# Kernel optimization log

Measured on AMD Instinct MI355X. Metric: run time of the kernel, lower is better.

Reference implementation:

```python
"""Bidirectional hybrid encoder trunk: DEPTH interleaved pre-norm residual layers.

Layer i uses token mixer (i mod 3): 0 = multi-scale centred pooling mixer (PoolFormer style),
1 = bidirectional chunked gated linear attention (GLA), 2 = grouped-query attention with
per-head q/k RMSNorm and 2-D axial rotary positions, swept in 128-query blocks.
Every branch is Mamba-style gated: a single combined input projection produces the mixer
streams plus a SiLU gate of the branch width that multiplies the mixer output before the
single output projection. Each sub-layer is adaLN-modulated (shift, scale, gate) by a
per-sequence conditioning vector c. A final RMSNorm closes the trunk.

Inputs:  x (BATCH, SEQ, D_MODEL) float32, c (BATCH, D_MODEL) float32, plus weights.
Output:  (BATCH, SEQ, D_MODEL).
"""
import jax, jax.numpy as jnp
from jax import lax

D_MODEL = 2048
BATCH = 4
SEQ = 8192
DEPTH = 4

N_MIXERS = 3
GRID_W = 64
BRANCH_W = D_MODEL
NORM_EPS = 1e-6

POOL_WINDOWS = (2, 4, 8, 16)
N_POOL_GROUPS = 4
POOL_GROUP_DIM = BRANCH_W // N_POOL_GROUPS

GLA_HEADS = 4
GLA_KEY_W = D_MODEL // 2
GLA_VAL_W = BRANCH_W
GLA_DK = GLA_KEY_W // GLA_HEADS
GLA_DV = GLA_VAL_W // GLA_HEADS
GLA_LOWRANK = 16
GLA_TAU = 16.0
GLA_CHUNK = 64

ATTN_HEAD_DIM = 128
ATTN_HEADS = BRANCH_W // ATTN_HEAD_DIM
ATTN_KV_HEADS = 4
ATTN_GROUP = ATTN_HEADS // ATTN_KV_HEADS
ATTN_Q_W = ATTN_HEADS * ATTN_HEAD_DIM
ATTN_KV_W = ATTN_KV_HEADS * ATTN_HEAD_DIM
ATTN_BLOCK = 128
ROPE_AXIS_DIM = ATTN_HEAD_DIM // 2
ROPE_THETA = 10000.0


def rms_norm(x, eps=NORM_EPS):
    xf = x.astype(jnp.float32)
    return (xf * lax.rsqrt(jnp.mean(xf * xf, axis=-1, keepdims=True) + eps)).astype(x.dtype)


def ada_modulation(c, w, b):
    m = jnp.dot(jax.nn.silu(c), w) + b
    shift, scale, gate = jnp.split(m, 3, axis=-1)
    return shift[:, None], scale[:, None], gate[:, None]


def centred_window_mean(u, w):
    """Mean of u over positions [t - w//2, t + w//2 - 1] clipped to the sequence (pad excluded)."""
    T = u.shape[1]
    csum = jnp.cumsum(u.astype(jnp.float32), axis=1)
    P = jnp.concatenate([jnp.zeros_like(csum[:, :1]), csum], axis=1)
    t = jnp.arange(T)
    lo = jnp.maximum(t - w // 2, 0)
    hi = jnp.minimum(t + w // 2, T)
    cnt = (hi - lo).astype(jnp.float32)
    return ((P[:, hi] - P[:, lo]) / cnt[None, :, None]).astype(u.dtype)


def pool_mixer(h, w_in, w_grp, scale, w_out):
    B, T, _ = h.shape
    u, g = jnp.split(h @ w_in, 2, axis=-1)
    ug = u.reshape(B, T, N_POOL_GROUPS, POOL_GROUP_DIM)
    pooled = jnp.stack(
        [centred_window_mean(ug[:, :, i], w) - ug[:, :, i] for i, w in enumerate(POOL_WINDOWS)],
        axis=2)
    y = jnp.einsum('btgc,gcd->btgd', pooled, w_grp).reshape(B, T, BRANCH_W) * scale
    return (y * jax.nn.silu(g)) @ w_out


def gla_chunked_scan(q, k, v, log_a, include_diag):
    """One-direction GLA: S_t = diag(a_t) S_{t-1} + k_t v_t^T, o_t = q_t S_t (inclusive) or
    q_t (S_t - k_t v_t^T) (strict). q,k,log_a: (B,T,H,DK); v: (B,T,H,DV) -> (B,T,H,DV) float32."""
    B, T, H, DK = q.shape
    DV = v.shape[-1]
    nc = T // GLA_CHUNK

    def to_chunks(z):
        return z.astype(jnp.float32).reshape(B, nc, GLA_CHUNK, H, z.shape[-1]).transpose(1, 0, 3, 2, 4)

    qc, kc, vc, ac = to_chunks(q), to_chunks(k), to_chunks(v), to_chunks(log_a)
    mask = jnp.tril(jnp.ones((GLA_CHUNK, GLA_CHUNK), dtype=bool), 0 if include_diag else -1)

    def step(S, inp):
        qi, ki, vi, ai = inp
        b = jnp.cumsum(ai, axis=2)
        o_inter = jnp.einsum('bhcd,bhde->bhce', qi * jnp.exp(b), S)
        diff = b[:, :, :, None, :] - b[:, :, None, :, :]
        decay = jnp.exp(jnp.where(mask[:, :, None], diff, -jnp.inf))
        A = jnp.sum(qi[:, :, :, None, :] * ki[:, :, None, :, :] * decay, axis=-1)
        o_intra = jnp.einsum('bhij,bhje->bhie', A, vi)
        b_last = b[:, :, -1:, :]
        S_new = jnp.exp(b_last[:, :, 0, :])[..., None] * S + jnp.einsum(
            'bhjd,bhje->bhde', ki * jnp.exp(b_last - b), vi)
        return S_new, o_inter + o_intra

    S0 = jnp.zeros((B, H, DK, DV), jnp.float32)
    _, o = lax.scan(step, S0, (qc, kc, vc, ac))
    return o.transpose(1, 0, 3, 2, 4).reshape(B, T, H, DV)


def gla_mixer(h, w_in, fwd_w1, fwd_w2, fwd_b, bwd_w1, bwd_w2, bwd_b, norm_g, w_out):
    B, T, _ = h.shape
    q, k, v, g = jnp.split(h @ w_in, [GLA_KEY_W, 2 * GLA_KEY_W, 2 * GLA_KEY_W + GLA_VAL_W], axis=-1)
    q = (q * GLA_DK ** -0.5).reshape(B, T, GLA_HEADS, GLA_DK)
    k = k.reshape(B, T, GLA_HEADS, GLA_DK)
    v = v.reshape(B, T, GLA_HEADS, GLA_DV)

    def log_decay(w1, w2, b):
        z = ((h @ w1) @ w2 + b).astype(jnp.float32)
        return (jax.nn.log_sigmoid(z) / GLA_TAU).reshape(B, T, GLA_HEADS, GLA_DK)

    rev = lambda z: z[:, ::-1]
    o_fwd = gla_chunked_scan(q, k, v, log_decay(fwd_w1, fwd_w2, fwd_b), include_diag=True)
    o_bwd = rev(gla_chunked_scan(rev(q), rev(k), rev(v), rev(log_decay(bwd_w1, bwd_w2, bwd_b)),
                                 include_diag=False))
    o = (rms_norm(o_fwd + o_bwd) * norm_g).reshape(B, T, GLA_VAL_W).astype(h.dtype)
    return (o * jax.nn.silu(g)) @ w_out


def axial_rope_tables(T):
    rows = T // GRID_W
    t = jnp.arange(T)
    row = (t // GRID_W - rows // 2).astype(jnp.float32)
    col = (t % GRID_W - GRID_W // 2).astype(jnp.float32)
    inv = ROPE_THETA ** (-jnp.arange(0, ROPE_AXIS_DIM, 2, dtype=jnp.float32) / ROPE_AXIS_DIM)
    ang = jnp.concatenate([row[:, None] * inv, col[:, None] * inv], axis=-1)
    return jnp.cos(ang), jnp.sin(ang)


def apply_rope(x, cos, sin):
    """Interleaved-pair rotation; x has the token axis at position 1."""
    shp = (cos.shape[0],) + (1,) * (x.ndim - 3) + (cos.shape[1],)
    cos = cos.reshape(shp).astype(x.dtype)
    sin = sin.reshape(shp).astype(x.dtype)
    xr = x.reshape(x.shape[:-1] + (-1, 2))
    x0, x1 = xr[..., 0], xr[..., 1]
    return jnp.stack([x0 * cos - x1 * sin, x0 * sin + x1 * cos], axis=-1).reshape(x.shape)


def attn_mixer(h, w_in, q_norm_g, k_norm_g, w_out):
    B, T, _ = h.shape
    q, k, v, g = jnp.split(h @ w_in, [ATTN_Q_W, ATTN_Q_W + ATTN_KV_W, ATTN_Q_W + 2 * ATTN_KV_W], axis=-1)
    q = rms_norm(q.reshape(B, T, ATTN_KV_HEADS, ATTN_GROUP, ATTN_HEAD_DIM)) * q_norm_g
    k = rms_norm(k.reshape(B, T, ATTN_KV_HEADS, ATTN_HEAD_DIM)) * k_norm_g
    v = v.reshape(B, T, ATTN_KV_HEADS, ATTN_HEAD_DIM)
    cos, sin = axial_rope_tables(T)
    q = apply_rope(q, cos, sin) * ATTN_HEAD_DIM ** -0.5
    k = apply_rope(k, cos, sin)
    nb = T // ATTN_BLOCK
    qb = q.reshape(B, nb, ATTN_BLOCK, ATTN_KV_HEADS, ATTN_GROUP, ATTN_HEAD_DIM).transpose(1, 0, 2, 3, 4, 5)

    def block(qi):
        s = jnp.einsum('bqkgd,bskd->bkgqs', qi, k, preferred_element_type=jnp.float32)
        p = jax.nn.softmax(s, axis=-1).astype(v.dtype)
        return jnp.einsum('bkgqs,bskd->bqkgd', p, v)

    o = lax.map(block, qb).transpose(1, 0, 2, 3, 4, 5).reshape(B, T, ATTN_Q_W)
    return (o * jax.nn.silu(g)) @ w_out


def setup_inputs(seed: int = 0) -> dict:
    key = jax.random.key(seed)
    ks = iter(jax.random.split(key, 40))
    n_pool = len(range(0, DEPTH, N_MIXERS))
    n_gla = len(range(1, DEPTH, N_MIXERS))
    n_attn = len(range(2, DEPTH, N_MIXERS))
    D = D_MODEL

    def nrm(shape, scale):
        return jax.random.normal(next(ks), shape, jnp.float32) * scale

    def gain(shape):
        return 1.0 + 0.1 * jax.random.normal(next(ks), shape, jnp.float32)

    return {
        "x": nrm((BATCH, SEQ, D), 1.0),
        "c": nrm((BATCH, D), 1.0),
        "w_mod": nrm((DEPTH, D, 3 * D), 0.5 * D ** -0.5),
        "b_mod": nrm((DEPTH, 3 * D), 0.02),
        "pool_w_in": nrm((n_pool, D, 2 * BRANCH_W), D ** -0.5),
        "pool_w_grp": nrm((n_pool, N_POOL_GROUPS, POOL_GROUP_DIM, POOL_GROUP_DIM), POOL_GROUP_DIM ** -0.5),
        "pool_scale": gain((n_pool, BRANCH_W)),
        "pool_w_out": nrm((n_pool, BRANCH_W, D), BRANCH_W ** -0.5),
        "gla_w_in": nrm((n_gla, D, 2 * GLA_KEY_W + 2 * GLA_VAL_W), D ** -0.5),
        "gla_fwd_w1": nrm((n_gla, D, GLA_LOWRANK), D ** -0.5),
        "gla_fwd_w2": nrm((n_gla, GLA_LOWRANK, GLA_KEY_W), GLA_LOWRANK ** -0.5),
        "gla_fwd_b": nrm((n_gla, GLA_KEY_W), 0.1),
        "gla_bwd_w1": nrm((n_gla, D, GLA_LOWRANK), D ** -0.5),
        "gla_bwd_w2": nrm((n_gla, GLA_LOWRANK, GLA_KEY_W), GLA_LOWRANK ** -0.5),
        "gla_bwd_b": nrm((n_gla, GLA_KEY_W), 0.1),
        "gla_norm_g": gain((n_gla, GLA_DV)),
        "gla_w_out": nrm((n_gla, GLA_VAL_W, D), GLA_VAL_W ** -0.5),
        "attn_w_in": nrm((n_attn, D, 2 * ATTN_Q_W + 2 * ATTN_KV_W), D ** -0.5),
        "attn_q_norm_g": gain((n_attn, ATTN_HEAD_DIM)),
        "attn_k_norm_g": gain((n_attn, ATTN_HEAD_DIM)),
        "attn_w_out": nrm((n_attn, ATTN_Q_W, D), ATTN_Q_W ** -0.5),
        "final_norm_g": gain((D,)),
    }


def reference(x, c, w_mod, b_mod, pool_w_in, pool_w_grp, pool_scale, pool_w_out,
              gla_w_in, gla_fwd_w1, gla_fwd_w2, gla_fwd_b, gla_bwd_w1, gla_bwd_w2, gla_bwd_b,
              gla_norm_g, gla_w_out, attn_w_in, attn_q_norm_g, attn_k_norm_g, attn_w_out,
              final_norm_g):
    for i in range(DEPTH):
        shift, scale, gate = ada_modulation(c, w_mod[i], b_mod[i])
        h = rms_norm(x) * (1.0 + scale) + shift
        kind, j = i % N_MIXERS, i // N_MIXERS
        if kind == 0:
            y = pool_mixer(h, pool_w_in[j], pool_w_grp[j], pool_scale[j], pool_w_out[j])
        elif kind == 1:
            y = gla_mixer(h, gla_w_in[j], gla_fwd_w1[j], gla_fwd_w2[j], gla_fwd_b[j],
                          gla_bwd_w1[j], gla_bwd_w2[j], gla_bwd_b[j], gla_norm_g[j], gla_w_out[j])
        else:
            y = attn_mixer(h, attn_w_in[j], attn_q_norm_g[j], attn_k_norm_g[j], attn_w_out[j])
        x = x + gate * y
    return rms_norm(x) * final_norm_g
```

## Files before the change

### kernel.hip

```cpp
#include <hip/hip_runtime.h>
#include <hip/hip_bf16.h>
#include <hip/hip_cooperative_groups.h>
#include <cstdio>
#include <cstdint>
#include <cmath>
namespace cg = cooperative_groups;

constexpr int NB = 4, SEQ = 8192, DM = 2048, MTOK = NB * SEQ;
constexpr float NEPS = 1e-6f;
constexpr size_t MiB = (size_t)1 << 20;
constexpr size_t WS_MOD = 0;
constexpr size_t WS_ROPE = 1 * MiB;
constexpr size_t WS_R = 5 * MiB;
constexpr size_t WS_DL = 9 * MiB;
constexpr size_t WS_W1T = 13 * MiB;
constexpr size_t WS_BAR = 15 * MiB;
constexpr size_t WS_WB = 16 * MiB;
constexpr size_t WS_HB = 52 * MiB;
constexpr size_t WS_PROJ = 180 * MiB;
constexpr size_t WS_QKK = 564 * MiB;
constexpr size_t WS_END = 948 * MiB;

typedef unsigned short bf16_t;
typedef short bf16x8 __attribute__((ext_vector_type(8)));
typedef float f32x4 __attribute__((ext_vector_type(4)));
typedef unsigned u32x4 __attribute__((ext_vector_type(4)));
typedef unsigned u32x2 __attribute__((ext_vector_type(2)));
#define LAS __attribute__((address_space(3)))

typedef float f32x2 __attribute__((ext_vector_type(2)));
typedef __bf16 bf16x2_t __attribute__((ext_vector_type(2)));
__device__ __forceinline__ unsigned cvt_pk_bf16(float lo, float hi) { f32x2 v = {lo, hi}; bf16x2_t b = __builtin_convertvector(v, bf16x2_t); return __builtin_bit_cast(unsigned, b); }
__device__ __forceinline__ float bf_lo(unsigned w) { return __uint_as_float(w << 16); }
__device__ __forceinline__ float bf_hi(unsigned w) { return __uint_as_float(w & 0xffff0000u); }
__device__ __forceinline__ float bf2f(bf16_t b) { return __uint_as_float(((unsigned)b) << 16); }
__device__ __forceinline__ bf16_t f2bf(float f) { unsigned u = __float_as_uint(f); u += 0x7fffu + ((u >> 16) & 1u); return (bf16_t)(u >> 16); }
__device__ __forceinline__ float silu_f(float v) { return v * __builtin_amdgcn_rcpf(1.f + __builtin_amdgcn_exp2f(-1.4426950408889634f * v)); }
__device__ __forceinline__ float wave_sum(float v) {
#pragma unroll
    for (int o = 1; o < 64; o <<= 1) v += __shfl_xor(v, o);
    return v;
}
__device__ __forceinline__ int opaque_tid() { int t; asm volatile("v_mov_b32 %0, %1" : "=v"(t) : "v"((int)threadIdx.x)); return t; }

namespace pg8 {
#define PG8_LAS __attribute__((address_space(3)))
constexpr int BM = 256, BK = 64, HALF = 128, HTB = HALF * BK * 2  , STAGE_BYTES = 8 * HTB, NXCD = 8, WGM = 8;
__host__ __device__ __forceinline__ int lds_byte(int r, int c) { const int st = (r >> 4) * 2 + (c >> 5), rr = r & 15, cc = c & 31, ob = rr * 64 + cc * 2; return st * 1024 + (ob ^ (((ob >> 9) & 1) << 5)); }
__host__ __device__ __forceinline__ void stage_rc(int b, int& R, int& C) { const int st = b / 1024, sb = b % 1024, swz = sb ^ (((sb >> 9) & 1) << 5); R = (st >> 1) * 16 + swz / 64; C = (st & 1) * 32 + (swz % 64) / 2; }
__host__ __device__ __forceinline__ int perm32(int rho) { const int n = rho >> 4, i = rho & 15; return 8 * (i >> 2) + 4 * n + (i & 3); }
struct Unit { int pm, pn; };
struct Gemm { const bf16_t* A; const bf16_t* Bt; int M, N, K, lda, ldb, grp;
    __device__ __forceinline__ const char* aptr(const Unit& u) const { return (const char*)(A + (size_t)u.pm * BM * lda + (grp ? (size_t)(u.pn >> 1) * K : (size_t)0)); }
    __device__ __forceinline__ const char* bptr(const Unit& u) const { return (const char*)(Bt + (size_t)u.pn * BM * ldb); } };
struct StaticOrder {
    int nM, nN, nwg, G, c;
    __host__ __device__ void init(int M, int N, int G_, int c_) { nM = M / BM; nN = N / BM; nwg = nM * nN; G = G_; c = c_; }
    __host__ __device__ bool next(int i, Unit& u) const {
        const long L = (long)i * G + c; if (L >= nwg) return false;
        int wgid = (int)L; { const int q = nwg / NXCD, r = nwg % NXCD, xcd = wgid % NXCD, off = wgid / NXCD; wgid = (xcd < r ? xcd * (q + 1) : r * (q + 1) + (xcd - r) * q) + off; }
        const int nig = WGM * nN, gid = wgid / nig, fm = gid * WGM, gsz = (nM - fm) < WGM ? (nM - fm) : WGM;
        u.pm = fm + ((wgid % nig) % gsz); u.pn = (wgid % nig) / gsz; return true;
    }
    __device__ __forceinline__ void a_ready(const Unit&) const {}
    __device__ __forceinline__ void done(const Unit&) const {}
};
struct EpiStore {
    static constexpr bool PERM = true, AFTER_DRAIN = false;
    bf16_t* O; int ldc;
    __device__ __forceinline__ void operator()(const f32x4 (&acc)[2][2][4][2], const Unit& u, int wr, int wc, int fr, int fq) const {
        const int row0 = u.pm * BM + wr * 64 + fr, col0 = u.pn * BM + wc * 32 + 8 * fq;
#pragma unroll
        for (int ai = 0; ai < 2; ++ai)
#pragma unroll
            for (int m = 0; m < 4; ++m) { bf16_t* rowp = O + (size_t)(row0 + ai * HALF + m * 16) * ldc + col0;
#pragma unroll
                for (int bj = 0; bj < 2; ++bj) { const f32x4 v0 = acc[ai][bj][m][0], v1 = acc[ai][bj][m][1];
                    u32x4 w; w.x = cvt_pk_bf16(v0[0], v0[1]); w.y = cvt_pk_bf16(v0[2], v0[3]); w.z = cvt_pk_bf16(v1[0], v1[1]); w.w = cvt_pk_bf16(v1[2], v1[3]);
                    *(u32x4*)(rowp + bj * HALF) = w; } }
    }
};
struct EpiPool {
    static constexpr bool PERM = true, AFTER_DRAIN = false;
    bf16_t* O; const bf16_t* G; int ldg; const float* scale;
    __device__ __forceinline__ void operator()(const f32x4 (&acc)[2][2][4][2], const Unit& u, int wr, int wc, int fr, int fq) const {
        const int row0 = u.pm * BM + wr * 64 + fr, col0 = u.pn * BM + wc * 32 + 8 * fq;
        f32x4 sv[2][2];
#pragma unroll
        for (int bj = 0; bj < 2; ++bj)
#pragma unroll
            for (int n = 0; n < 2; ++n) sv[bj][n] = *(const f32x4*)(scale + col0 + bj * HALF + 4 * n);
#pragma unroll
        for (int ai = 0; ai < 2; ++ai)
#pragma unroll
            for (int m = 0; m < 4; ++m) { const size_t row = (size_t)(row0 + ai * HALF + m * 16);
#pragma unroll
                for (int bj = 0; bj < 2; ++bj) { const u32x4 gw = *(const u32x4*)(G + row * ldg + col0 + bj * HALF);
                    const f32x4 v0 = acc[ai][bj][m][0] * sv[bj][0], v1 = acc[ai][bj][m][1] * sv[bj][1];
                    u32x4 w;
                    w.x = cvt_pk_bf16(v0[0] * silu_f(bf_lo(gw.x)), v0[1] * silu_f(bf_hi(gw.x))); w.y = cvt_pk_bf16(v0[2] * silu_f(bf_lo(gw.y)), v0[3] * silu_f(bf_hi(gw.y)));
                    w.z = cvt_pk_bf16(v1[0] * silu_f(bf_lo(gw.z)), v1[1] * silu_f(bf_hi(gw.z))); w.w = cvt_pk_bf16(v1[2] * silu_f(bf_lo(gw.w)), v1[3] * silu_f(bf_hi(gw.w)));
                    *(u32x4*)(O + row * 2048 + col0 + bj * HALF) = w; } }
    }
};
struct EpiRes {
    static constexpr bool PERM = false, AFTER_DRAIN = false;
    const float* xi; float* xo; const float* gate;
    __device__ __forceinline__ void operator()(const f32x4 (&acc)[2][2][4][2], const Unit& u, int wr, int wc, int fr, int fq) const {
        const int row0 = u.pm * BM + wr * 64 + fr, col0 = u.pn * BM + wc * 32 + 4 * fq;
        const float* gp = gate + (size_t)((u.pm * BM) / SEQ) * 6144 + col0;
        f32x4 gv[2][2];
#pragma unroll
        for (int bj = 0; bj < 2; ++bj)
#pragma unroll
            for (int n = 0; n < 2; ++n) gv[bj][n] = *(const f32x4*)(gp + bj * HALF + n * 16);
#pragma unroll
        for (int ai = 0; ai < 2; ++ai)
#pragma unroll
            for (int m = 0; m < 4; ++m) { const size_t off = (size_t)(row0 + ai * HALF + m * 16) * 2048 + col0;
#pragma unroll
                for (int bj = 0; bj < 2; ++bj)
#pragma unroll
                    for (int n = 0; n < 2; ++n) { const f32x4 xv = *(const f32x4*)(xi + off + bj * HALF + n * 16);
                        *(f32x4*)(xo + off + bj * HALF + n * 16) = xv + gv[bj][n] * acc[ai][bj][m][n]; }
                asm volatile("" ::: "memory"); }
    }
};
template <class Epi, class Sched>
__device__ __forceinline__ void gemm_phase(PG8_LAS unsigned char* lds, const Gemm g, const Sched& S, const Epi& E) {
    const int tid = opaque_tid(), wid = __builtin_amdgcn_readfirstlane(tid >> 6), lane = tid & 63, wr = wid >> 2, wc = wid & 3, fr = lane & 15, fq = lane >> 4;
    const int K = g.K, nt = K / BK;
    unsigned voffA[2], voffB[2];
#pragma unroll
    for (int i = 0; i < 2; ++i) { int R, C; stage_rc(tid * 16 + i * 8192, R, C); const int Rb = Epi::PERM ? ((R & ~31) + perm32(R & 31)) : R;
        voffA[i] = (unsigned)(R * g.lda + C) * 2u; voffB[i] = (unsigned)(Rb * g.ldb + C) * 2u; }
    const size_t kstep = (size_t)(BK * 2);
    const size_t hstepA = (size_t)HALF * g.lda * 2, hstepB = (size_t)HALF * g.ldb * 2;
    const unsigned ldsw = (unsigned)wid * 1024u;
    const int aoff = lds_byte(wr * 64 + fr, fq * 8), boff = lds_byte(wc * 32 + fr, fq * 8);
#define PG8_SA(b, h) (((b) * 2 + (h)) * HTB)
#define PG8_SB(b, h) ((4 + (b) * 2 + (h)) * HTB)
#define PG8_STAGE(bufoff, gbase, voff) do { _Pragma("unroll") for (int _i = 0; _i < 2; ++_i) \
        __builtin_amdgcn_global_load_lds((const unsigned*)((const char*)(gbase) + (voff)[_i]), (PG8_LAS unsigned*)(lds + (bufoff) + ldsw + _i * 8192), 16, 0, 0); } while (0)
#define PG8_LDA(dst, b, h) do { _Pragma("unroll") for (int m = 0; m < 4; ++m) _Pragma("unroll") for (int k = 0; k < 2; ++k) dst[m][k] = *(const PG8_LAS bf16x8*)(lds + PG8_SA(b, h) + aoff + m * 2048 + k * 1024); } while (0)
#define PG8_LDB(dst, b, h) do { _Pragma("unroll") for (int n = 0; n < 2; ++n) _Pragma("unroll") for (int k = 0; k < 2; ++k) dst[n][k] = *(const PG8_LAS bf16x8*)(lds + PG8_SB(b, h) + boff + n * 2048 + k * 1024); } while (0)
#define PG8_MMA(ai, bj, At, Bt) do { __builtin_amdgcn_s_setprio(1); _Pragma("unroll") for (int m = 0; m < 4; ++m) _Pragma("unroll") for (int n = 0; n < 2; ++n) _Pragma("unroll") for (int k = 0; k < 2; ++k) \
        acc[ai][bj][m][n] = __builtin_amdgcn_mfma_f32_16x16x32_bf16(Bt[n][k], At[m][k], acc[ai][bj][m][n], 0, 0, 0); __builtin_amdgcn_s_setprio(0); } while (0)
#define PG8_WAIT_V(n) asm volatile("s_waitcnt vmcnt(" #n ")" ::: "memory")
#define PG8_WAIT_L(n) asm volatile("s_waitcnt lgkmcnt(" #n ")" ::: "memory")
#define PG8_BAR __builtin_amdgcn_s_barrier()
#define PG8_SCHED __builtin_amdgcn_sched_barrier(0)
    Unit cur, nxt; int ui = 0;
    if (!S.next(0, cur)) return;
    f32x4 acc[2][2][4][2];
#pragma unroll
    for (int a = 0; a < 2; ++a)
#pragma unroll
        for (int b = 0; b < 2; ++b)
#pragma unroll
            for (int m = 0; m < 4; ++m)
#pragma unroll
                for (int n = 0; n < 2; ++n) acc[a][b][m][n] = (f32x4){0.f, 0.f, 0.f, 0.f};
    bf16x8 At[4][2], B0[2][2], B1[2][2];
    const char* cA = g.aptr(cur); const char* cB = g.bptr(cur);
    S.a_ready(cur);
    PG8_STAGE(PG8_SB(0, 0), cB, voffB); PG8_STAGE(PG8_SA(0, 0), cA, voffA); PG8_STAGE(PG8_SB(0, 1), cB + hstepB, voffB); PG8_STAGE(PG8_SA(0, 1), cA + hstepA, voffA);
    if (wr == 1) PG8_BAR;
    PG8_WAIT_V(4); PG8_BAR;
    PG8_STAGE(PG8_SB(1, 0), cB + kstep, voffB); PG8_STAGE(PG8_SA(1, 0), cA + kstep, voffA); PG8_STAGE(PG8_SB(1, 1), cB + hstepB + kstep, voffB);
    PG8_WAIT_V(6); PG8_BAR;
    for (;;) {
        const bool has_next = S.next(ui + 1, nxt);
        const char* nA = has_next ? g.aptr(nxt) : cA; const char* nB = has_next ? g.bptr(nxt) : cB;
        for (int t = 0; t < nt; t += 2) {
            const bool last = (t == nt - 2);
            const char* a1 = cA + (size_t)(t + 1) * kstep;
            const char* a2 = last ? nA : cA + (size_t)(t + 2) * kstep; const char* b2 = last ? nB : cB + (size_t)(t + 2) * kstep;
            const char* a3 = a2 + kstep; const char* b3 = b2 + kstep;
            if (last && has_next) S.a_ready(nxt);
            PG8_LDB(B0, 0, 0); PG8_SCHED; PG8_LDA(At, 0, 0); PG8_STAGE(PG8_SA(1, 1), a1 + hstepA, voffA);
            PG8_WAIT_L(8); PG8_BAR; PG8_WAIT_L(0); PG8_MMA(0, 0, At, B0); PG8_BAR; PG8_SCHED;
            PG8_LDB(B1, 0, 1); PG8_STAGE(PG8_SB(0, 0), b2, voffB);
            PG8_BAR; PG8_WAIT_L(0); PG8_MMA(0, 1, At, B1); PG8_BAR;
            PG8_LDA(At, 0, 1); PG8_STAGE(PG8_SA(0, 0), a2, voffA);
            PG8_BAR; PG8_WAIT_L(0); PG8_MMA(1, 0, At, B0); PG8_BAR; PG8_SCHED;
            PG8_STAGE(PG8_SB(0, 1), b2 + hstepB, voffB);
            PG8_WAIT_V(6); PG8_BAR; PG8_MMA(1, 1, At, B1); PG8_BAR;
            PG8_LDB(B0, 1, 0); PG8_SCHED; PG8_LDA(At, 1, 0); PG8_STAGE(PG8_SA(0, 1), a2 + hstepA, voffA);
            PG8_WAIT_L(8); PG8_BAR; PG8_WAIT_L(0); PG8_MMA(0, 0, At, B0); PG8_BAR; PG8_SCHED;
            PG8_LDB(B1, 1, 1); PG8_STAGE(PG8_SB(1, 0), b3, voffB);
            PG8_BAR; PG8_WAIT_L(0); PG8_MMA(0, 1, At, B1); PG8_BAR;
            PG8_LDA(At, 1, 1); PG8_STAGE(PG8_SA(1, 0), a3, voffA);
            PG8_BAR; PG8_WAIT_L(0); PG8_MMA(1, 0, At, B0); PG8_BAR; PG8_SCHED;
            PG8_STAGE(PG8_SB(1, 1), b3 + hstepB, voffB);
            PG8_WAIT_V(6); PG8_BAR; PG8_MMA(1, 1, At, B1); PG8_BAR;
        }
            if constexpr (!Epi::AFTER_DRAIN) { E(acc, cur, wr, wc, fr, fq); S.done(cur); }
            if (!has_next) break;
#pragma unroll
        for (int a = 0; a < 2; ++a)
#pragma unroll
            for (int b = 0; b < 2; ++b)
#pragma unroll
                for (int m = 0; m < 4; ++m)
#pragma unroll
                    for (int n = 0; n < 2; ++n) acc[a][b][m][n] = (f32x4){0.f, 0.f, 0.f, 0.f};
        cur = nxt; cA = nA; cB = nB; ++ui;
    }
    PG8_WAIT_V(0);
    if (wr == 0) PG8_BAR;
    PG8_BAR;
    if constexpr (Epi::AFTER_DRAIN) { E.fused(acc, cur, wr, wc, fr, fq, lds, wid, lane); S.done(cur); }
#undef PG8_SA
#undef PG8_SB
#undef PG8_STAGE
#undef PG8_LDA
#undef PG8_LDB
#undef PG8_MMA
#undef PG8_WAIT_V
#undef PG8_WAIT_L
#undef PG8_BAR
#undef PG8_SCHED
}
}


namespace attn {
using bf16 = __hip_bfloat16;
constexpr int   D = 128, NW = 8, QBLK = 32, KVBLK = 64;
constexpr float SCALE = 0.088388347648318440f;
constexpr float THR = 8.f;
constexpr int SDEPTH = 1;
constexpr int LDQ = 5120, LDK = 5120, LDO = 2048;
constexpr size_t SHM_V = KVBLK * D * 2, SHM_K = KVBLK * D * 2, SHM_ATTN = 2 * SHM_V + 2 * SHM_K + NW * 64 * 4;
using bf16x8 = __attribute__((ext_vector_type(8))) short;
using s16x4  = __attribute__((ext_vector_type(4))) short;
using f32x16 = __attribute__((ext_vector_type(16))) float;
using f32x8  = __attribute__((ext_vector_type(8))) float;
using u32x4  = __attribute__((ext_vector_type(4))) unsigned;
#define KSWZ(row, colB) ((row) * 256 + ((colB) ^ (((row) & 7) << 4)))
#define SBAR() __builtin_amdgcn_sched_barrier(0)
__device__ __forceinline__ int crow(int r, int hi) { return (r & 3) + 8 * (r >> 2) + 4 * hi; }
__device__ __forceinline__ unsigned cvtpk(float lo, float hi) {
  unsigned r; asm volatile("v_cvt_pk_bf16_f32 %0, %1, %2" : "=v"(r) : "v"(lo), "v"(hi)); return r;
}
template <typename TIn> struct Stage;
template <> struct Stage<bf16>  { using T = bf16x8;
  __device__ static __forceinline__ T ld8(const bf16* p) { return *reinterpret_cast<const bf16x8*>(p); }
  __device__ static __forceinline__ bf16x8 tobf(T x) { return x; } };
template <> struct Stage<float> { using T = f32x8;
  __device__ static __forceinline__ T ld8(const float* p) { return *reinterpret_cast<const f32x8*>(p); }
  __device__ static __forceinline__ bf16x8 tobf(T x) {
    u32x4 w = {cvtpk(x[0], x[1]), cvtpk(x[2], x[3]), cvtpk(x[4], x[5]), cvtpk(x[6], x[7])}; return *reinterpret_cast<bf16x8*>(&w); } };

__device__ __forceinline__ void partialSM(f32x16& p0, f32x16& p1, float& m_reg, float& mn, float& alpha) {
  constexpr float C = SCALE * 1.4426950408889634f;
  float pmax = p0[0]; for (int r = 1; r < 16; ++r) pmax = fmaxf(pmax, p0[r]); for (int r = 0; r < 16; ++r) pmax = fmaxf(pmax, p1[r]);
  { auto rr = __builtin_amdgcn_permlane32_swap(__float_as_uint(pmax), __float_as_uint(pmax), false, false);
    pmax = fmaxf(__uint_as_float(rr[0]), __uint_as_float(rr[1])); }
  if (__builtin_expect(__all(pmax - m_reg <= THR / SCALE), 1)) { mn = m_reg; alpha = 1.f; }
  else { mn = fmaxf(m_reg, pmax); alpha = __builtin_amdgcn_exp2f((m_reg - mn) * C); m_reg = mn; }
  float mnC = -mn * C;
  for (int r = 0; r < 16; ++r) p0[r] = fmaf(p0[r], C, mnC); for (int r = 0; r < 16; ++r) p1[r] = fmaf(p1[r], C, mnC);
  for (int r = 0; r < 16; ++r) p0[r] = __builtin_amdgcn_exp2f(p0[r]);
}
__device__ __forceinline__ void finishSM(f32x16& p0, f32x16& p1, float alpha, float& l_reg, bf16x8& pa0, bf16x8& pa1, bf16x8& pa2, bf16x8& pa3) {
  for (int r = 0; r < 16; ++r) p1[r] = __builtin_amdgcn_exp2f(p1[r]);
  float ps = 0; for (int r = 0; r < 16; ++r) ps += p0[r]; for (int r = 0; r < 16; ++r) ps += p1[r];
  { auto rr = __builtin_amdgcn_permlane32_swap(__float_as_uint(ps), __float_as_uint(ps), false, false);
    ps = __uint_as_float(rr[0]) + __uint_as_float(rr[1]); }
  l_reg = l_reg * alpha + ps;
#define PK4(P, BASE, OUT) do { unsigned a0 = cvtpk(P[BASE + 0], P[BASE + 1]), a1 = cvtpk(P[BASE + 2], P[BASE + 3]);   \
    unsigned b0 = cvtpk(P[BASE + 4], P[BASE + 5]), b1 = cvtpk(P[BASE + 6], P[BASE + 7]);                              \
    auto r0 = __builtin_amdgcn_permlane32_swap(a0, b0, false, false); auto r1 = __builtin_amdgcn_permlane32_swap(a1, b1, false, false); \
    u32x4 w = {r0[0], r1[0], r0[1], r1[1]}; OUT = *reinterpret_cast<bf16x8*>(&w); } while (0)
  PK4(p0, 0, pa0); PK4(p0, 8, pa1); PK4(p1, 0, pa2); PK4(p1, 8, pa3);
#undef PK4
}
__device__ __forceinline__ void qkt(f32x16& p0, f32x16& p1, const bf16* Ks, const bf16x8* qr, int r32, int hi) {
  p0 = f32x16{}; p1 = f32x16{};
  for (int d0 = 0; d0 < 8; ++d0) { int cb = (d0 * 16 + hi * 8) * 2;
    bf16x8 b0 = *reinterpret_cast<const bf16x8*>((const char*)Ks + KSWZ(r32, cb));
    bf16x8 b1 = *reinterpret_cast<const bf16x8*>((const char*)Ks + KSWZ(32 + r32, cb));
    p0 = __builtin_amdgcn_mfma_f32_32x32x16_bf16(b0, qr[d0], p0, 0, 0, 0);
    p1 = __builtin_amdgcn_mfma_f32_32x32x16_bf16(b1, qr[d0], p1, 0, 0, 0); }
}
__device__ __forceinline__ int v_st(int k, int c) { const int kk = (k & ~0xC) | ((k & 4) << 1) | ((k & 8) >> 1); return ((kk >> 3) * 4 + (c >> 5)) * 512 + ((kk & 7) * 32 + (c & 31)) * 2; }
__device__ __forceinline__ int v_rd_base(int lane) { return ((lane & 3) << 3) | (((lane >> 2) & 3) << 6) | (((lane >> 4) & 1) << 5) | (((lane >> 5) & 1) << 8); }
constexpr int v_rd_off(int d0, int ks, int half) { return d0 * 512 + ks * 4096 + half * 2048; }
template <int OFF> __device__ __forceinline__ s16x4 tr_read(int vb) {
  s16x4 r; asm volatile("ds_read_b64_tr_b16 %0, %1 offset:%2" : "=&v"(r) : "v"(vb), "i"(OFF) : "memory"); return r;
}
template <int D0> __device__ __forceinline__ void pv_one(f32x16& od, int vb, bf16x8 pa0, bf16x8 pa1, bf16x8 pa2, bf16x8 pa3) {
  const s16x4 l0 = tr_read<v_rd_off(D0, 0, 0)>(vb), h0 = tr_read<v_rd_off(D0, 0, 1)>(vb), l1 = tr_read<v_rd_off(D0, 1, 0)>(vb), h1 = tr_read<v_rd_off(D0, 1, 1)>(vb);
  const s16x4 l2 = tr_read<v_rd_off(D0, 2, 0)>(vb), h2 = tr_read<v_rd_off(D0, 2, 1)>(vb), l3 = tr_read<v_rd_off(D0, 3, 0)>(vb), h3 = tr_read<v_rd_off(D0, 3, 1)>(vb);
  asm volatile("s_waitcnt lgkmcnt(0)" ::: "memory"); SBAR();
#define PK(L, H) (bf16x8){L[0], L[1], L[2], L[3], H[0], H[1], H[2], H[3]}
  od = __builtin_amdgcn_mfma_f32_32x32x16_bf16(pa0, PK(l0, h0), od, 0, 0, 0);
  od = __builtin_amdgcn_mfma_f32_32x32x16_bf16(pa1, PK(l1, h1), od, 0, 0, 0);
  od = __builtin_amdgcn_mfma_f32_32x32x16_bf16(pa2, PK(l2, h2), od, 0, 0, 0);
  od = __builtin_amdgcn_mfma_f32_32x32x16_bf16(pa3, PK(l3, h3), od, 0, 0, 0);
#undef PK
}
__device__ __forceinline__ void pv_d0(f32x16* o, int vb, bf16x8 pa0, bf16x8 pa1, bf16x8 pa2, bf16x8 pa3) {
  pv_one<0>(o[0], vb, pa0, pa1, pa2, pa3); pv_one<1>(o[1], vb, pa0, pa1, pa2, pa3); pv_one<2>(o[2], vb, pa0, pa1, pa2, pa3); pv_one<3>(o[3], vb, pa0, pa1, pa2, pa3);
}

template <typename TQ>
__device__ __forceinline__ void attn_dense_body(const TQ* __restrict__ Qb, const bf16* __restrict__ Kh, const bf16* __restrict__ Vh,
                                                const unsigned short* __restrict__ Gb, unsigned short* __restrict__ Ob, int seq, char* lds) {
  using St = Stage<bf16>; using SQ = Stage<TQ>;
  const int tid = opaque_tid(), wid = tid >> 6, lane = tid & 63, r32 = lane & 31, hi = lane >> 5;
  bf16* V_lds = (bf16*)lds; bf16* K_lds = (bf16*)(lds + 2 * SHM_V);
  float* ws = (float*)(lds + 2 * SHM_V + 2 * SHM_K) + wid * 64; float* li_l = ws; float* al_l = ws + 32;
  float m_reg = -1e30f, l_reg = 0; f32x16 o[4] = {}; bf16x8 qr[8];
  const TQ* Qw = Qb + (long)(wid * QBLK + r32) * LDQ + hi * 8;
#pragma unroll
  for (int d0 = 0; d0 < 8; ++d0) qr[d0] = SQ::tobf(SQ::ld8(Qw + d0 * 16));
  const int sr = tid >> 4, sc = (tid & 15) * 8, vst0 = v_st(sr, sc), vst1 = v_st(32 + sr, sc);
  const int vb0 = (int)(uintptr_t)V_lds + v_rd_base(lane);
  struct { typename St::T vs0, vs1, ks0, ks1; } sr_[SDEPTH];
#define SLOAD(i, k0) do { sr_[i].vs0 = St::ld8(&Vh[(long)((k0) + sr) * LDK + sc]); sr_[i].vs1 = St::ld8(&Vh[(long)((k0) + 32 + sr) * LDK + sc]); \
    sr_[i].ks0 = St::ld8(&Kh[(long)((k0) + sr) * LDK + sc]); sr_[i].ks1 = St::ld8(&Kh[(long)((k0) + 32 + sr) * LDK + sc]); } while (0)
#define SWRITE(b, i) do { *(bf16x8*)((char*)V_lds + (b) * SHM_V + vst0) = St::tobf(sr_[i].vs0);          \
    *(bf16x8*)((char*)V_lds + (b) * SHM_V + vst1) = St::tobf(sr_[i].vs1); int kc = sc * 2;               \
    *(bf16x8*)((char*)K_lds + (b) * SHM_K + KSWZ(sr, kc)) = St::tobf(sr_[i].ks0);                       \
    *(bf16x8*)((char*)K_lds + (b) * SHM_K + KSWZ(32 + sr, kc)) = St::tobf(sr_[i].ks1); } while (0)
#define SWAIT() do { if constexpr (SDEPTH == 2) asm volatile("s_waitcnt vmcnt(4)" ::: "memory"); else asm volatile("s_waitcnt vmcnt(0)" ::: "memory"); } while (0)
#define RESC(a) do { if (__any((a) < 1.f)) { if (hi == 0) al_l[r32] = (a); asm volatile("s_waitcnt lgkmcnt(0)" ::: "memory"); \
    for (int d = 0; d < 4; ++d) for (int r = 0; r < 16; ++r) o[d][r] *= al_l[crow(r, hi)]; } } while (0)
  f32x16 pA0, pA1, pB0, pB1; float mnA, mnB, alA, alB; bf16x8 pa0, pa1, pa2, pa3; const int NT = seq / KVBLK;
  constexpr int SE = 0, SO = SDEPTH - 1;
  SLOAD(SE, 0); asm volatile("s_waitcnt vmcnt(0)" ::: "memory"); SWRITE(0, SE); __syncthreads();
  qkt(pA0, pA1, K_lds, qr, r32, hi); partialSM(pA0, pA1, m_reg, mnA, alA);
  SLOAD(SO, KVBLK); if constexpr (SDEPTH == 2) { if (2 < NT) SLOAD(SE, 2 * KVBLK); }
  SWAIT(); SWRITE(1, SO); __syncthreads();
  for (int j = 1; j + 1 < NT; j += 2) {
    SBAR(); qkt(pB0, pB1, (bf16*)((char*)K_lds + SHM_K), qr, r32, hi);
    finishSM(pA0, pA1, alA, l_reg, pa0, pa1, pa2, pa3); SBAR();
    SLOAD(SO, (j + SDEPTH) * KVBLK); SBAR();
    pv_d0(o, vb0, pa0, pa1, pa2, pa3); partialSM(pB0, pB1, m_reg, mnB, alB);
    __syncthreads(); SWAIT(); SWRITE(0, SE);
    RESC(alB); __syncthreads();
    SBAR(); qkt(pA0, pA1, K_lds, qr, r32, hi);
    finishSM(pB0, pB1, alB, l_reg, pa0, pa1, pa2, pa3); SBAR();
    if (SDEPTH == 1 || j + 3 < NT) SLOAD(SE, (j + 1 + SDEPTH) * KVBLK); SBAR();
    pv_d0(o, vb0 + (int)SHM_V, pa0, pa1, pa2, pa3); partialSM(pA0, pA1, m_reg, mnA, alA);
    __syncthreads(); SWAIT(); SWRITE(1, SO);
    RESC(alA); __syncthreads();
  }
  SBAR(); qkt(pB0, pB1, (bf16*)((char*)K_lds + SHM_K), qr, r32, hi);
  finishSM(pA0, pA1, alA, l_reg, pa0, pa1, pa2, pa3); SBAR();
  pv_d0(o, vb0, pa0, pa1, pa2, pa3); partialSM(pB0, pB1, m_reg, mnB, alB);
  __syncthreads(); RESC(alB);
  finishSM(pB0, pB1, alB, l_reg, pa0, pa1, pa2, pa3); SBAR();
  pv_d0(o, vb0 + (int)SHM_V, pa0, pa1, pa2, pa3);
  if (hi == 0) li_l[r32] = l_reg; asm volatile("s_waitcnt lgkmcnt(0)" ::: "memory");
  float rli[16];
#pragma unroll
  for (int r = 0; r < 16; ++r) rli[r] = __builtin_amdgcn_rcpf(li_l[crow(r, hi)]);
  unsigned short* Ow = Ob + (long)(wid * QBLK) * LDO + r32; const unsigned short* Gw = Gb + (long)(wid * QBLK) * LDQ + r32;
#pragma unroll
  for (int r = 0; r < 16; ++r) { const int orow = crow(r, hi);
    const unsigned short* gp = Gw + (long)orow * LDQ; unsigned short* op = Ow + (long)orow * LDO;
    float gv[4];
#pragma unroll
    for (int d0 = 0; d0 < 4; ++d0) gv[d0] = __uint_as_float(((unsigned)gp[d0 * 32]) << 16);
#pragma unroll
    for (int d0 = 0; d0 < 4; ++d0) {
      const float sg = gv[d0] * __builtin_amdgcn_rcpf(1.f + __builtin_amdgcn_exp2f(-1.4426950408889634f * gv[d0]));
      const float val = o[d0][r] * rli[r] * sg; unsigned u = __float_as_uint(val); u += 0x7fffu + ((u >> 16) & 1u);
      op[d0 * 32] = (unsigned short)(u >> 16); }
    asm volatile("" ::: "memory"); }
#undef SLOAD
#undef SWRITE
#undef SWAIT
#undef RESC
}
}

struct Args {
    const float *x, *c, *w_mod, *b_mod, *pool_w_in, *pool_w_grp, *pool_scale, *pool_w_out;
    const float *gla_w_in, *gla_fwd_w1, *gla_fwd_w2, *gla_fwd_b, *gla_bwd_w1, *gla_bwd_w2, *gla_bwd_b, *gla_norm_g, *gla_w_out;
    const float *attn_w_in, *attn_qg, *attn_kg, *attn_w_out, *final_g;
    float* out; unsigned char* ws;
};
#define LDS_WAIT() asm volatile("s_waitcnt lgkmcnt(0)" ::: "memory")

__device__ __forceinline__ void transpose_item(const float* W, int K, int N, bf16_t* WT, int row_off, LAS float* scr, int item, int lane) {
    const int nblk = N / 32, kb = item / nblk, nb = item % nblk, k0 = 64 * kb, n0 = 32 * nb;
#pragma unroll 8
    for (int i = 0; i < 32; ++i) { const int kk = 2 * i + (lane >> 5); scr[kk * 33 + (lane & 31)] = W[(size_t)(k0 + kk) * N + n0 + (lane & 31)]; }
    LDS_WAIT();
    const int c = lane & 7;
#pragma unroll
    for (int j = 0; j < 4; ++j) { const int n = (lane >> 3) + 8 * j; const LAS float* s = scr + (8 * c) * 33 + n;
        u32x4 o; o.x = cvt_pk_bf16(s[0 * 33], s[1 * 33]); o.y = cvt_pk_bf16(s[2 * 33], s[3 * 33]); o.z = cvt_pk_bf16(s[4 * 33], s[5 * 33]); o.w = cvt_pk_bf16(s[6 * 33], s[7 * 33]);
        *(u32x4*)(WT + (size_t)(row_off + n0 + n) * K + k0 + 8 * c) = o; }
    LDS_WAIT();
}
__device__ __forceinline__ void phase_weights(const Args& a, int L, LAS unsigned char* lds) {
    const int tid_ = opaque_tid(), lane = tid_ & 63, wave = __builtin_amdgcn_readfirstlane(tid_ >> 6), gw = blockIdx.x * 8 + wave, NGW = gridDim.x * 8; (void)wave; (void)gw; (void)NGW; (void)lane;
    LAS float* scr = (LAS float*)(lds + wave * 8704);
    bf16_t* WB = (bf16_t*)(a.ws + WS_WB); bf16_t* WBG = (bf16_t*)(a.ws + WS_WB + 16 * MiB); bf16_t* WBO = (bf16_t*)(a.ws + WS_WB + 24 * MiB);
    const int kind = L % 3, j = L / 3;
    if (kind == 0) {
        const float* win = a.pool_w_in + (size_t)j * 2048 * 4096; const float* wgrp = a.pool_w_grp + (size_t)j * 4 * 512 * 512; const float* wout = a.pool_w_out + (size_t)j * 2048 * 2048;
        constexpr int I_IN = 32 * 128, I_G = 8 * 16, I_OUT = 32 * 64;
        for (int it = gw; it < I_IN + 4 * I_G + I_OUT; it += NGW) {
            int r = it;
            if (r < I_IN) { transpose_item(win, 2048, 4096, WB, 0, scr, r, lane); continue; } r -= I_IN;
            if (r < 4 * I_G) { const int g = r / I_G; transpose_item(wgrp + (size_t)g * 512 * 512, 512, 512, WBG, g * 512, scr, r % I_G, lane); continue; } r -= 4 * I_G;
            transpose_item(wout, 2048, 2048, WBO, 0, scr, r, lane);
        }
    } else if (kind == 1) {
        constexpr int I_IN = 32 * 192, I_OUT = 32 * 64;
        for (int it = gw; it < I_IN + I_OUT; it += NGW) {
            int r = it;
            if (r < I_IN) { transpose_item(a.gla_w_in, 2048, 6144, WB, 0, scr, r, lane); continue; } r -= I_IN;
            transpose_item(a.gla_w_out, 2048, 2048, WBO, 0, scr, r, lane);
        }
        bf16_t* W1T = (bf16_t*)(a.ws + WS_W1T);
        for (int i = gw * 64 + lane; i < 32 * 2048; i += NGW * 64) { const int n = i >> 11, k = i & 2047;
            W1T[i] = f2bf(n < 16 ? a.gla_fwd_w1[k * 16 + n] : a.gla_bwd_w1[k * 16 + n - 16]); }
    } else {
        constexpr int I_IN = 32 * 160, I_OUT = 32 * 64;
        for (int it = gw; it < I_IN + I_OUT; it += NGW) {
            int r = it;
            if (r < I_IN) { transpose_item(a.attn_w_in, 2048, 5120, WB, 0, scr, r, lane); continue; } r -= I_IN;
            transpose_item(a.attn_w_out, 2048, 2048, WBO, 0, scr, r, lane);
        }
    }
}
__device__ __forceinline__ void phase_norm_mod(const float* x, const float* modL, bf16_t* hb) {
    const int tid_ = opaque_tid(), lane = tid_ & 63, wave = __builtin_amdgcn_readfirstlane(tid_ >> 6), gw = blockIdx.x * 8 + wave, NGW = gridDim.x * 8; (void)wave; (void)gw; (void)NGW; (void)lane;
    for (int m = gw; m < MTOK; m += NGW) {
        const f32x4* xr = (const f32x4*)(x + (size_t)m * DM) + lane;
        f32x4 v[8]; float s = 0.f;
#pragma unroll
        for (int j = 0; j < 8; ++j) { v[j] = xr[64 * j]; s += (v[j].x * v[j].x + v[j].y * v[j].y) + (v[j].z * v[j].z + v[j].w * v[j].w); }
        const float rstd = __builtin_amdgcn_rsqf(wave_sum(s) * (1.f / DM) + NEPS);
        const float* mp = modL + (size_t)(m / SEQ) * 6144;
        u32x2* o8 = (u32x2*)(hb + (size_t)m * DM) + lane;
#pragma unroll
        for (int j = 0; j < 8; ++j) { const f32x4 sh = *((const f32x4*)mp + lane + 64 * j), sc = *((const f32x4*)(mp + 2048) + lane + 64 * j);
            const f32x4 h = v[j] * rstd * (sc + 1.f) + sh; u32x2 w; w.x = cvt_pk_bf16(h.x, h.y); w.y = cvt_pk_bf16(h.z, h.w); o8[64 * j] = w; }
    }
}
__device__ __forceinline__ void phase_final_norm(float* x, const float* g) {
    const int tid_ = opaque_tid(), lane = tid_ & 63, wave = __builtin_amdgcn_readfirstlane(tid_ >> 6), gw = blockIdx.x * 8 + wave, NGW = gridDim.x * 8; (void)wave; (void)gw; (void)NGW; (void)lane;
    for (int m = gw; m < MTOK; m += NGW) {
        f32x4* xr = (f32x4*)(x + (size_t)m * DM) + lane;
        f32x4 v[8]; float s = 0.f;
#pragma unroll
        for (int j = 0; j < 8; ++j) { v[j] = xr[64 * j]; s += (v[j].x * v[j].x + v[j].y * v[j].y) + (v[j].z * v[j].z + v[j].w * v[j].w); }
        const float rstd = __builtin_amdgcn_rsqf(wave_sum(s) * (1.f / DM) + NEPS);
#pragma unroll
        for (int j = 0; j < 8; ++j) { const f32x4 gg = *((const f32x4*)g + lane + 64 * j); xr[64 * j] = v[j] * rstd * gg; }
    }
}
__device__ __forceinline__ void phase_mod(const Args& a, LAS unsigned char* lds, float* mod) {
    LAS float* sc = (LAS float*)lds; LAS float* part = (LAS float*)(lds + 32768);
    const int tid = opaque_tid();
    if ((int)blockIdx.x >= 192) return;
    for (int i = tid; i < 8192; i += 512) sc[i] = silu_f(a.c[i]);
    __syncthreads();
    for (int item = blockIdx.x; item < 192; item += gridDim.x) {
        const int layer = item / 48, n0 = (item % 48) * 128, ks = tid >> 5, cq = tid & 31;
        f32x4 acc[4];
#pragma unroll
        for (int b = 0; b < 4; ++b) acc[b] = (f32x4){0.f, 0.f, 0.f, 0.f};
        const float* wp = a.w_mod + ((size_t)layer * 2048 + ks * 128) * 6144 + n0 + cq * 4;
#pragma unroll 8
        for (int k = 0; k < 128; ++k) { const f32x4 w = *(const f32x4*)(wp + (size_t)k * 6144); const int kk = ks * 128 + k;
#pragma unroll
            for (int b = 0; b < 4; ++b) acc[b] += w * sc[b * 2048 + kk]; }
#pragma unroll
        for (int b = 0; b < 4; ++b) *(LAS f32x4*)(part + (ks * 4 + b) * 128 + cq * 4) = acc[b];
        __syncthreads();
        { const int b = tid >> 7, col = tid & 127; float s = a.b_mod[layer * 6144 + n0 + col];
#pragma unroll
          for (int q = 0; q < 16; ++q) s += part[(q * 4 + b) * 128 + col];
          mod[(size_t)(layer * 4 + b) * 6144 + n0 + col] = s; }
        __syncthreads();
    }
}
__device__ __forceinline__ void phase_rope_table(float* rc, float* rs) {
    for (int idx = blockIdx.x * 512 + opaque_tid(); idx < SEQ * 64; idx += gridDim.x * 512) {
        const int t = idx >> 6, i = idx & 63;
        const float pos = (i < 32) ? (float)((t >> 6) - 64) : (float)((t & 63) - 32);
        const float inv = __builtin_amdgcn_exp2f(-(float)(i & 31) * 0.41524101186092029f);
        const float ang = pos * inv;
        const double xd = (double)ang; const double n = __builtin_rint(xd * 0.63661977236758134); const float rf = (float)(xd - n * 1.5707963267948966);
        const int q = ((int)n) & 3; const float r2 = rf * rf;
        const float sn = rf + rf * r2 * (-1.6666667e-1f + r2 * (8.3333333e-3f + r2 * (-1.9841270e-4f + r2 * 2.7557319e-6f)));
        const float cs = 1.f + r2 * (-0.5f + r2 * (4.1666667e-2f + r2 * (-1.3888889e-3f + r2 * (2.4801587e-5f + r2 * -2.7557319e-7f))));
        const float co = (q == 0) ? cs : (q == 1) ? -sn : (q == 2) ? -cs : sn;
        const float si = (q == 0) ? sn : (q == 1) ? cs : (q == 2) ? -sn : -cs;
        rc[idx] = co; rs[idx] = si;
    }
}
__device__ __forceinline__ void phase_pool(const bf16_t* proj  , bf16_t* pooled) {
    const int tid_ = opaque_tid(), lane = tid_ & 63, wave = __builtin_amdgcn_readfirstlane(tid_ >> 6), gw = blockIdx.x * 8 + wave, NGW = gridDim.x * 8; (void)wave; (void)gw; (void)NGW; (void)lane;
    for (int m = gw; m < MTOK; m += NGW) {
        const int t = m & (SEQ - 1); const bf16_t* base = proj + (size_t)(m - t) * 4096;
#pragma unroll
        for (int j = 0; j < 4; ++j) {
            const int half = 1 << j, lo = (t - half) > 0 ? (t - half) : 0, hi = (t + half) < SEQ ? (t + half) : SEQ, c = (j * 64 + lane) * 8;
            float s[8];
#pragma unroll
            for (int q = 0; q < 8; ++q) s[q] = 0.f;
            for (int r = lo; r < hi; ++r) { const u32x4 w = *(const u32x4*)(base + (size_t)r * 4096 + c);
                s[0] += bf_lo(w.x); s[1] += bf_hi(w.x); s[2] += bf_lo(w.y); s[3] += bf_hi(w.y); s[4] += bf_lo(w.z); s[5] += bf_hi(w.z); s[6] += bf_lo(w.w); s[7] += bf_hi(w.w); }
            const u32x4 u = *(const u32x4*)(base + (size_t)t * 4096 + c); const float ic = 1.f / (float)(hi - lo);
            u32x4 o; o.x = cvt_pk_bf16(s[0] * ic - bf_lo(u.x), s[1] * ic - bf_hi(u.x)); o.y = cvt_pk_bf16(s[2] * ic - bf_lo(u.y), s[3] * ic - bf_hi(u.y));
            o.z = cvt_pk_bf16(s[4] * ic - bf_lo(u.z), s[5] * ic - bf_hi(u.z)); o.w = cvt_pk_bf16(s[6] * ic - bf_lo(u.w), s[7] * ic - bf_hi(u.w));
            *(u32x4*)(pooled + (size_t)m * 2048 + c) = o;
        }
    }
}
__device__ __forceinline__ void phase_qknorm_rope(bf16_t* proj, const float* qg, const float* kg, const float* rc, const float* rs) {
    const int tid_ = opaque_tid(), lane = tid_ & 63, wave = __builtin_amdgcn_readfirstlane(tid_ >> 6), gw = blockIdx.x * 8 + wave, NGW = gridDim.x * 8; (void)wave; (void)gw; (void)NGW; (void)lane;
    const float q0 = qg[2 * lane], q1 = qg[2 * lane + 1], k0 = kg[2 * lane], k1 = kg[2 * lane + 1];
    for (int m = gw; m < MTOK; m += NGW) {
        const int t = m & (SEQ - 1); const float co = rc[t * 64 + lane], si = rs[t * 64 + lane];
        unsigned* row = (unsigned*)(proj + (size_t)m * 5120) + lane;
        unsigned w[20];
#pragma unroll
        for (int h = 0; h < 20; ++h) w[h] = row[h * 64];
#pragma unroll
        for (int h = 0; h < 20; ++h) {
            const float x0 = bf_lo(w[h]), x1 = bf_hi(w[h]);
            const float rstd = __builtin_amdgcn_rsqf(wave_sum(x0 * x0 + x1 * x1) * (1.f / 128.f) + NEPS);
            const float y0 = x0 * rstd * (h < 16 ? q0 : k0), y1 = x1 * rstd * (h < 16 ? q1 : k1);
            row[h * 64] = cvt_pk_bf16(y0 * co - y1 * si, y0 * si + y1 * co);
        }
    }
}

__device__ __forceinline__ f32x4 mfma16(bf16x8 x, bf16x8 y, f32x4 acc) { return __builtin_amdgcn_mfma_f32_16x16x32_bf16(x, y, acc, 0, 0, 0); }

__device__ __forceinline__ void phase_gla_lowrank(const bf16_t* hb, const bf16_t* w1t, float* R) {
    const int tid_ = opaque_tid(), lane = tid_ & 63, wave = __builtin_amdgcn_readfirstlane(tid_ >> 6), gw = blockIdx.x * 8 + wave, NGW = gridDim.x * 8; (void)wave; (void)gw; (void)NGW; (void)lane;
    const int fr = lane & 15, fq = lane >> 4;
    for (int u = gw; u < MTOK / 16; u += NGW) {
        const bf16_t* ap = hb + (size_t)(u * 16 + fr) * 2048 + fq * 8; const bf16_t* wp = w1t + (size_t)fr * 2048 + fq * 8;
        f32x4 acc0 = (f32x4){0.f, 0.f, 0.f, 0.f}, acc1 = acc0;
#pragma unroll 8
        for (int ks = 0; ks < 64; ++ks) { const bf16x8 av = *(const bf16x8*)(ap + ks * 32);
            acc0 = mfma16(*(const bf16x8*)(wp + ks * 32), av, acc0); acc1 = mfma16(*(const bf16x8*)(wp + 16 * 2048 + ks * 32), av, acc1); }
        float* rp = R + (size_t)(u * 16 + fr) * 32 + 4 * fq;
        *(f32x4*)rp = acc0; *(f32x4*)(rp + 16) = acc1;
    }
}
__device__ __forceinline__ void phase_gla_prep(const Args& a, LAS unsigned char* lds) {
    LAS float* rl = (LAS float*)lds;
    const int tid = opaque_tid(), dir = __builtin_amdgcn_readfirstlane(tid >> 8), d = tid & 255;
    const bf16_t* proj = (const bf16_t*)(a.ws + WS_PROJ); const float* R = (const float*)(a.ws + WS_R); float* DL = (float*)(a.ws + WS_DL);
    bf16_t* QT = (bf16_t*)(a.ws + WS_QKK) + (size_t)dir * MTOK * 1024; bf16_t* KT = (bf16_t*)(a.ws + WS_QKK + 128 * MiB) + (size_t)dir * MTOK * 1024;
    bf16_t* KH = (bf16_t*)(a.ws + WS_QKK + 256 * MiB);
    const float* w2 = dir ? a.gla_bwd_w2 : a.gla_fwd_w2; const float* bs = dir ? a.gla_bwd_b : a.gla_fwd_b;
    for (int u = blockIdx.x; u < 2048; u += gridDim.x) {
        const int b = u >> 9, cc = (u >> 2) & 127, h = u & 3, col = h * 256 + d; const size_t tok0 = (size_t)b * SEQ + cc * 64;
        *(LAS f32x4*)(rl + tid * 4) = *(const f32x4*)(R + tok0 * 32 + tid * 4);
        float w2c[16];
#pragma unroll
        for (int c = 0; c < 16; ++c) w2c[c] = w2[c * 1024 + col];
        const float bias = bs[col];
        __syncthreads();
        float bb[64]; float run = 0.f;
#pragma unroll
        for (int i = 0; i < 64; ++i) { const int t = dir ? 63 - i : i; float z = bias;
#pragma unroll
            for (int c4 = 0; c4 < 4; ++c4) { const f32x4 rv = *(const LAS f32x4*)(rl + t * 32 + dir * 16 + c4 * 4);
                z += rv.x * w2c[c4 * 4] + rv.y * w2c[c4 * 4 + 1] + rv.z * w2c[c4 * 4 + 2] + rv.w * w2c[c4 * 4 + 3]; }
            const float ls = fminf(z, 0.f) - __logf(1.f + __expf(-fabsf(z)));
            run += ls * 0.0625f; bb[i] = run; }
        const float blast = run;
        bf16_t* khp = KH + ((((size_t)dir * 4 + b) * 128 + cc) * 4 + h) * (256 * 64) + (size_t)d * 64;
#pragma unroll
        for (int gi = 0; gi < 8; ++gi) {
            float kh[8];
#pragma unroll
            for (int q = 0; q < 8; ++q) { const int i = gi * 8 + q, t = dir ? 63 - i : i;
                const float qv = bf2f(proj[(tok0 + t) * 6144 + col]), kv = bf2f(proj[(tok0 + t) * 6144 + 1024 + col]);
                QT[(tok0 + t) * 1024 + col] = f2bf(qv * 0.0625f * __expf(bb[i])); KT[(tok0 + t) * 1024 + col] = f2bf(kv * __expf(-bb[i]));
                kh[q] = kv * __expf(blast - bb[i]); }
            u32x4 o;
            if (dir) { o.x = cvt_pk_bf16(kh[7], kh[6]); o.y = cvt_pk_bf16(kh[5], kh[4]); o.z = cvt_pk_bf16(kh[3], kh[2]); o.w = cvt_pk_bf16(kh[1], kh[0]); }
            else     { o.x = cvt_pk_bf16(kh[0], kh[1]); o.y = cvt_pk_bf16(kh[2], kh[3]); o.z = cvt_pk_bf16(kh[4], kh[5]); o.w = cvt_pk_bf16(kh[6], kh[7]); }
            *(u32x4*)(khp + (dir ? 56 - gi * 8 : gi * 8)) = o;
        }
        DL[(((size_t)dir * 4 + b) * 128 + cc) * 1024 + col] = __expf(blast);
        __syncthreads();
    }
}
constexpr int SC_PQ = 528, SC_PS = 144;
constexpr int SC_QT = 0, SC_KT = SC_QT + 64 * SC_PQ, SC_KH = SC_KT + 64 * SC_PQ, SC_VT = SC_KH + 256 * SC_PS, SC_ST = SC_VT + 64 * SC_PS, SC_AM = SC_ST + 64 * SC_PQ, SC_DL = SC_AM + 64 * SC_PS, SC_END = SC_DL + 1024;
__device__ __forceinline__ bf16x8 frag(const LAS unsigned char* base, int pitch, int row, int ks, int fq) { return *(const LAS bf16x8*)(base + row * pitch + ks * 64 + fq * 16); }
__device__ __forceinline__ void phase_gla_scan(const Args& a, LAS unsigned char* lds) {
    const int tid = opaque_tid(), wave = __builtin_amdgcn_readfirstlane(tid >> 6), lane = tid & 63, fr = lane & 15, fq = lane >> 4;
    const bf16_t* proj = (const bf16_t*)(a.ws + WS_PROJ); const float* DLg = (const float*)(a.ws + WS_DL);
    for (int item = blockIdx.x; item < 256; item += gridDim.x) {
        const int xcd = item & 7, jj = item >> 3, bhd = xcd * 4 + (jj >> 3), es = jj & 7, b = bhd >> 3, h = (bhd >> 1) & 3, dir = bhd & 1;
        const bf16_t* QT = (const bf16_t*)(a.ws + WS_QKK) + (size_t)dir * MTOK * 1024 + h * 256;
        const bf16_t* KT = (const bf16_t*)(a.ws + WS_QKK + 128 * MiB) + (size_t)dir * MTOK * 1024 + h * 256;
        const bf16_t* KH = (const bf16_t*)(a.ws + WS_QKK + 256 * MiB);
        const bf16_t* V = proj + 2048 + h * 512 + es * 64;
        bf16_t* O = dir ? ((bf16_t*)(a.ws + WS_PROJ) + h * 512 + es * 64) : ((bf16_t*)(a.ws + WS_HB) + h * 512 + es * 64); const int ldo = dir ? 6144 : 2048;
        for (int i = tid; i < 64 * SC_PQ / 16; i += 512) *(LAS u32x4*)(lds + SC_ST + i * 16) = (u32x4){0u, 0u, 0u, 0u};
        f32x4 S[2][4];
#pragma unroll
        for (int i = 0; i < 2; ++i)
#pragma unroll
            for (int j = 0; j < 4; ++j) S[i][j] = (f32x4){0.f, 0.f, 0.f, 0.f};
        u32x4 rq[4], rk[4], rkh[4], rv; f32x4 rdl = (f32x4){0.f, 0.f, 0.f, 0.f};
#define SC_LOAD(c) do { const int cc_ = dir ? 127 - (c) : (c); const size_t tok0_ = (size_t)b * SEQ + cc_ * 64; \
        _Pragma("unroll") for (int i_ = 0; i_ < 4; ++i_) { const int idx_ = tid + 512 * i_; rq[i_] = *(const u32x4*)(QT + (tok0_ + (idx_ >> 5)) * 1024 + (idx_ & 31) * 8); rk[i_] = *(const u32x4*)(KT + (tok0_ + (idx_ >> 5)) * 1024 + (idx_ & 31) * 8); } \
        const bf16_t* khc_ = KH + ((((size_t)dir * 4 + b) * 128 + cc_) * 4 + h) * (256 * 64); \
        _Pragma("unroll") for (int i_ = 0; i_ < 4; ++i_) rkh[i_] = *(const u32x4*)(khc_ + (size_t)(tid + 512 * i_) * 8); \
        rv = *(const u32x4*)(V + (tok0_ + (tid >> 3)) * 6144 + (tid & 7) * 8); \
        if (tid < 64) rdl = *(const f32x4*)(DLg + (((size_t)dir * 4 + b) * 128 + cc_) * 1024 + h * 256 + tid * 4); } while (0)
        SC_LOAD(0);
        for (int c = 0; c < 128; ++c) {
            const int cc = dir ? 127 - c : c; const size_t tok0 = (size_t)b * SEQ + cc * 64;
#pragma unroll
            for (int i = 0; i < 4; ++i) { const int idx = tid + 512 * i; *(LAS u32x4*)(lds + SC_QT + (idx >> 5) * SC_PQ + (idx & 31) * 16) = rq[i]; *(LAS u32x4*)(lds + SC_KT + (idx >> 5) * SC_PQ + (idx & 31) * 16) = rk[i];
                *(LAS u32x4*)(lds + SC_KH + (idx >> 3) * SC_PS + (idx & 7) * 16) = rkh[i]; }
            { LAS bf16_t* vt = (LAS bf16_t*)(lds + SC_VT) + ((tid & 7) * 8) * (SC_PS / 2) + (tid >> 3);
              vt[0 * (SC_PS / 2)] = (bf16_t)(rv.x & 0xffffu); vt[1 * (SC_PS / 2)] = (bf16_t)(rv.x >> 16); vt[2 * (SC_PS / 2)] = (bf16_t)(rv.y & 0xffffu); vt[3 * (SC_PS / 2)] = (bf16_t)(rv.y >> 16);
              vt[4 * (SC_PS / 2)] = (bf16_t)(rv.z & 0xffffu); vt[5 * (SC_PS / 2)] = (bf16_t)(rv.z >> 16); vt[6 * (SC_PS / 2)] = (bf16_t)(rv.w & 0xffffu); vt[7 * (SC_PS / 2)] = (bf16_t)(rv.w >> 16); }
            if (tid < 64) *(LAS f32x4*)(lds + SC_DL + tid * 16) = rdl;
            __syncthreads();
            if (c + 1 < 128) SC_LOAD(c + 1);
            const int it = wave >> 1, et0 = (wave & 1) * 2;
            f32x4 oacc[2], am[2];
#pragma unroll
            for (int n = 0; n < 2; ++n) { oacc[n] = (f32x4){0.f, 0.f, 0.f, 0.f}; am[n] = (f32x4){0.f, 0.f, 0.f, 0.f}; }
#pragma unroll
            for (int ks = 0; ks < 8; ++ks) { const bf16x8 fqt = frag(lds + SC_QT, SC_PQ, it * 16 + fr, ks, fq);
#pragma unroll
                for (int n = 0; n < 2; ++n) { oacc[n] = mfma16(frag(lds + SC_ST, SC_PQ, (et0 + n) * 16 + fr, ks, fq), fqt, oacc[n]);
                                              am[n] = mfma16(frag(lds + SC_KT, SC_PQ, (et0 + n) * 16 + fr, ks, fq), fqt, am[n]); } }
#pragma unroll
            for (int n = 0; n < 2; ++n) { const int i = it * 16 + fr, j0 = (et0 + n) * 16 + 4 * fq; float v[4];
#pragma unroll
                for (int r = 0; r < 4; ++r) { const int j = j0 + r; const bool keep = dir ? (j > i) : (j <= i); v[r] = keep ? am[n][r] : 0.f; }
                u32x2 w; w.x = cvt_pk_bf16(v[0], v[1]); w.y = cvt_pk_bf16(v[2], v[3]); *(LAS u32x2*)(lds + SC_AM + i * SC_PS + j0 * 2) = w; }
            __syncthreads();
#pragma unroll
            for (int ks = 0; ks < 2; ++ks) { const bf16x8 fa = frag(lds + SC_AM, SC_PS, it * 16 + fr, ks, fq);
#pragma unroll
                for (int n = 0; n < 2; ++n) oacc[n] = mfma16(frag(lds + SC_VT, SC_PS, (et0 + n) * 16 + fr, ks, fq), fa, oacc[n]); }
#pragma unroll
            for (int n = 0; n < 2; ++n) { u32x2 w; w.x = cvt_pk_bf16(oacc[n][0], oacc[n][1]); w.y = cvt_pk_bf16(oacc[n][2], oacc[n][3]);
                *(u32x2*)(O + (tok0 + it * 16 + fr) * ldo + (et0 + n) * 16 + 4 * fq) = w; }
#pragma unroll
            for (int i = 0; i < 2; ++i) { const f32x4 dl4 = *(const LAS f32x4*)(lds + SC_DL + ((wave * 2 + i) * 16 + 4 * fq) * 4);
#pragma unroll
                for (int j = 0; j < 4; ++j) S[i][j] *= dl4; }
#pragma unroll
            for (int ks = 0; ks < 2; ++ks) {
                bf16x8 fv[4];
#pragma unroll
                for (int j = 0; j < 4; ++j) fv[j] = frag(lds + SC_VT, SC_PS, j * 16 + fr, ks, fq);
#pragma unroll
                for (int i = 0; i < 2; ++i) { const bf16x8 fk = frag(lds + SC_KH, SC_PS, (wave * 2 + i) * 16 + fr, ks, fq);
#pragma unroll
                    for (int j = 0; j < 4; ++j) S[i][j] = mfma16(fk, fv[j], S[i][j]); } }
            __syncthreads();
#pragma unroll
            for (int i = 0; i < 2; ++i)
#pragma unroll
                for (int j = 0; j < 4; ++j) { u32x2 w; w.x = cvt_pk_bf16(S[i][j][0], S[i][j][1]); w.y = cvt_pk_bf16(S[i][j][2], S[i][j][3]);
                    *(LAS u32x2*)(lds + SC_ST + (j * 16 + fr) * SC_PQ + ((wave * 2 + i) * 16 + 4 * fq) * 2) = w; }
        }
        __syncthreads();
#undef SC_LOAD
    }
}
__device__ __forceinline__ void phase_gla_post(bf16_t* hb, const bf16_t* proj, const float* ng) {
    const int tid_ = opaque_tid(), lane = tid_ & 63, wave = __builtin_amdgcn_readfirstlane(tid_ >> 6), gw = blockIdx.x * 8 + wave, NGW = gridDim.x * 8; (void)wave; (void)gw; (void)NGW; (void)lane;
    float g8[8];
#pragma unroll
    for (int q = 0; q < 8; ++q) g8[q] = ng[lane * 8 + q];
    for (int m = gw; m < MTOK; m += NGW) {
#pragma unroll
        for (int hh = 0; hh < 4; ++hh) { const int c = hh * 512 + lane * 8;
            const u32x4 wf = *(const u32x4*)(hb + (size_t)m * 2048 + c), wb = *(const u32x4*)(proj + (size_t)m * 6144 + c), wg = *(const u32x4*)(proj + (size_t)m * 6144 + 4096 + c);
            float o[8] = {bf_lo(wf.x) + bf_lo(wb.x), bf_hi(wf.x) + bf_hi(wb.x), bf_lo(wf.y) + bf_lo(wb.y), bf_hi(wf.y) + bf_hi(wb.y), bf_lo(wf.z) + bf_lo(wb.z), bf_hi(wf.z) + bf_hi(wb.z), bf_lo(wf.w) + bf_lo(wb.w), bf_hi(wf.w) + bf_hi(wb.w)};
            const float g[8] = {bf_lo(wg.x), bf_hi(wg.x), bf_lo(wg.y), bf_hi(wg.y), bf_lo(wg.z), bf_hi(wg.z), bf_lo(wg.w), bf_hi(wg.w)};
            float s = 0.f;
#pragma unroll
            for (int q = 0; q < 8; ++q) s += o[q] * o[q];
            const float rstd = __builtin_amdgcn_rsqf(wave_sum(s) * (1.f / 512.f) + NEPS);
#pragma unroll
            for (int q = 0; q < 8; ++q) o[q] = o[q] * rstd * g8[q] * silu_f(g[q]);
            u32x4 w; w.x = cvt_pk_bf16(o[0], o[1]); w.y = cvt_pk_bf16(o[2], o[3]); w.z = cvt_pk_bf16(o[4], o[5]); w.w = cvt_pk_bf16(o[6], o[7]);
            *(u32x4*)(hb + (size_t)m * 2048 + c) = w; }
    }
}

#define RLX_AGENT __ATOMIC_RELAXED, __HIP_MEMORY_SCOPE_AGENT
#define XB_TMO      128
#define XB_XCNT(j)  (256  + 64 * (j))
#define XB_XSUB(j)  (1280 + 64 * (j))
#define XB_XGEN(j)  (2304 + 64 * (j))
#define XB_TOP      3328
#define XB_TOPGEN   3392
#define XCD_BAR_WORDS 3456
#define XB_SPIN_CAP (1u << 18)

__device__ __forceinline__ unsigned xb_ld(unsigned* p)              { return __hip_atomic_load(p, __ATOMIC_RELAXED, __HIP_MEMORY_SCOPE_AGENT); }
__device__ __forceinline__ unsigned xb_add(unsigned* p, unsigned v) { return __hip_atomic_fetch_add(p, v, __ATOMIC_RELAXED, __HIP_MEMORY_SCOPE_AGENT); }
__device__ __forceinline__ unsigned xb_xcc_id() { return (unsigned)__builtin_amdgcn_s_getreg((3 << 11) | 20) & 0xFu; }
#define XB_SPIN(cond, bar) do { unsigned _sp = 0; while (cond) { __builtin_amdgcn_s_sleep(1); \
    if ((++_sp & 255u) == 0u) { if (xb_ld(&(bar)[XB_TMO])) break; if (_sp > XB_SPIN_CAP) { atomicAdd(&(bar)[XB_TMO], 1u); break; } } } } while (0)

struct XcdBarrier {
    unsigned* bar; unsigned x;
    volatile LAS unsigned* st;
};

__device__ __forceinline__ XcdBarrier xcd_barrier_post(unsigned* bar, volatile LAS unsigned* st) {
    XcdBarrier b; b.bar = bar; b.x = xb_xcc_id(); b.st = st;
    if (threadIdx.x == 0) (void)xb_add(&bar[XB_XCNT(b.x)], 1u);
    return b;
}
__device__ __forceinline__ void xcd_barrier_complete(unsigned* bar, unsigned x, unsigned& nloc, unsigned& nx) {
    const unsigned G = gridDim.x * gridDim.y * gridDim.z;
    unsigned sum, cnt, mine, sp = 0u;
    for (;;) {
        sum = 0u; cnt = 0u; mine = 0u;
#pragma unroll
        for (unsigned j = 0; j < 16; ++j) { const unsigned c = xb_ld(&bar[XB_XCNT(j)]); sum += c; cnt += (c > 0u) ? 1u : 0u; mine = (j == x) ? c : mine; }
        if (sum == G) break;
        __builtin_amdgcn_s_sleep(1);
        if ((++sp & 255u) == 0u) { if (xb_ld(&bar[XB_TMO])) break; if (sp > XB_SPIN_CAP) { atomicAdd(&bar[XB_TMO], 1u); break; } }
    }
    nloc = mine > 0u ? mine : 1u; nx = cnt > 0u ? cnt : 1u;
}

__device__ __forceinline__ void xcd_barrier(const XcdBarrier& b) {
    asm volatile("s_waitcnt vmcnt(0)" ::: "memory");
    __syncthreads();
    if (threadIdx.x == 0) {
        unsigned* bar = b.bar;
        __builtin_amdgcn_s_waitcnt(0);
        unsigned nloc = b.st[0], nx = b.st[1];
        if (nloc == 0u) { xcd_barrier_complete(bar, b.x, nloc, nx); b.st[0] = nloc; b.st[1] = nx; }
        const unsigned old = xb_add(&bar[XB_XSUB(b.x)], 1u);
        const unsigned gen = old / nloc;
        if (old + 1u == (gen + 1u) * nloc) {
            __builtin_amdgcn_fence(__ATOMIC_RELEASE, "agent");
            asm volatile("s_waitcnt vmcnt(0)" ::: "memory");
            const unsigned og = xb_add(&bar[XB_TOP], 1u);
            const unsigned tg = og / nx;
            if (og + 1u == (tg + 1u) * nx) xb_add(&bar[XB_TOPGEN], 1u);
            else XB_SPIN(xb_ld(&bar[XB_TOPGEN]) == tg, bar);
            __builtin_amdgcn_fence(__ATOMIC_ACQUIRE, "agent");
            xb_add(&bar[XB_XGEN(b.x)], 1u);
            asm volatile("s_waitcnt vmcnt(0)" ::: "memory");
        } else {
            XB_SPIN(xb_ld(&bar[XB_XGEN(b.x)]) == gen, bar);
            __builtin_amdgcn_fence(__ATOMIC_ACQUIRE, "agent");
            asm volatile("s_waitcnt vmcnt(0)" ::: "memory");
        }
    }
    __syncthreads();
}


constexpr int LDS_BYTES = 160 * 1024;
static_assert(SC_END <= LDS_BYTES - 64 && (int)attn::SHM_ATTN <= LDS_BYTES && pg8::STAGE_BYTES <= LDS_BYTES, "LDS map");

#define CG_SYNC() do { asm volatile("s_waitcnt vmcnt(0) lgkmcnt(0)" ::: "memory"); grid.sync(); __builtin_amdgcn_fence(__ATOMIC_ACQUIRE, "agent"); asm volatile("s_waitcnt vmcnt(0)" ::: "memory"); } while (0)
#define GRID_SYNC() xcd_barrier(xbar)
__global__ void __launch_bounds__(512, 2) fwd_megakernel(Args a) {
    extern __shared__ __attribute__((aligned(16))) unsigned char lds_raw[];
    LAS unsigned char* lds = (LAS unsigned char*)lds_raw;
    cg::grid_group grid = cg::this_grid();
    if (threadIdx.x < 16) ((LAS unsigned*)(lds + LDS_BYTES - 64))[threadIdx.x] = 0u;
    __syncthreads();
    XcdBarrier xbar = xcd_barrier_post((unsigned*)(a.ws + WS_BAR), (volatile LAS unsigned*)(lds + LDS_BYTES - 64));
    const int G = gridDim.x;
    float* mod = (float*)(a.ws + WS_MOD); float* rc = (float*)(a.ws + WS_ROPE); float* rs = rc + SEQ * 64;
    bf16_t* WB = (bf16_t*)(a.ws + WS_WB); bf16_t* WBG = (bf16_t*)(a.ws + WS_WB + 16 * MiB); bf16_t* WBO = (bf16_t*)(a.ws + WS_WB + 24 * MiB);
    bf16_t* HB = (bf16_t*)(a.ws + WS_HB); bf16_t* PROJ = (bf16_t*)(a.ws + WS_PROJ); bf16_t* YB = (bf16_t*)(a.ws + WS_QKK);

    phase_mod(a, lds, mod);
    __syncthreads();
    phase_rope_table(rc, rs);
    phase_weights(a, 0, lds);
    CG_SYNC();

#ifndef NLAYERS
#define NLAYERS 4
#endif
#ifndef REP_ATTN
#define REP_ATTN 1
#endif
#ifndef REP_SCAN
#define REP_SCAN 1
#endif
#ifndef REP_PREP
#define REP_PREP 1
#endif
#ifndef REP_GEMM0
#define REP_GEMM0 1
#endif
#ifndef REP_POOL
#define REP_POOL 1
#endif
#ifndef REP_SYNC
#define REP_SYNC 0
#endif
#ifndef REP_GRP
#define REP_GRP 1
#endif
#ifndef REP_OUT0
#define REP_OUT0 1
#endif
#ifndef REP_NORM
#define REP_NORM 1
#endif
    for (int rep = 0; rep < REP_SYNC; ++rep) GRID_SYNC();
    for (int L = 0; L < NLAYERS; ++L) {
        const int kind = L % 3, j = L / 3;
        const float* xin = (L == 0) ? a.x : a.out;
        const float* modL = mod + (size_t)L * 4 * 6144;
        if (L > 0) phase_weights(a, L, lds);
        for (int rep = 0; rep < REP_NORM; ++rep) {
        phase_norm_mod(xin, modL, HB);
        GRID_SYNC(); }
        if (kind == 0) {
            for (int rep = 0; rep < REP_GEMM0; ++rep) {
            { pg8::Gemm g{HB, WB, MTOK, 4096, 2048, 2048, 2048, 0}; pg8::StaticOrder S; S.init(MTOK, 4096, G, (int)blockIdx.x);
              pg8::EpiStore E{PROJ, 4096}; pg8::gemm_phase<pg8::EpiStore, pg8::StaticOrder>(lds, g, S, E); }
            GRID_SYNC(); }
            for (int rep = 0; rep < REP_POOL; ++rep) {
            phase_pool(PROJ, HB);
            GRID_SYNC(); }
            for (int rep = 0; rep < REP_GRP; ++rep) {
            { pg8::Gemm g{HB, WBG, MTOK, 2048, 512, 2048, 512, 1}; pg8::StaticOrder S; S.init(MTOK, 2048, G, (int)blockIdx.x);
              pg8::EpiPool E{YB, PROJ + 2048, 4096, a.pool_scale + (size_t)j * 2048}; pg8::gemm_phase<pg8::EpiPool, pg8::StaticOrder>(lds, g, S, E); }
            GRID_SYNC(); }
            for (int rep = 0; rep < (L == 0 ? REP_OUT0 : 1); ++rep) {
            { pg8::Gemm g{YB, WBO, MTOK, 2048, 2048, 2048, 2048, 0}; pg8::StaticOrder S; S.init(MTOK, 2048, G, (int)blockIdx.x);
              pg8::EpiRes E{xin, a.out, modL + 4096}; pg8::gemm_phase<pg8::EpiRes, pg8::StaticOrder>(lds, g, S, E); }
            GRID_SYNC(); }
        } else if (kind == 1) {
            phase_gla_lowrank(HB, (const bf16_t*)(a.ws + WS_W1T), (float*)(a.ws + WS_R));
            { pg8::Gemm g{HB, WB, MTOK, 6144, 2048, 2048, 2048, 0}; pg8::StaticOrder S; S.init(MTOK, 6144, G, (int)blockIdx.x);
              pg8::EpiStore E{PROJ, 6144}; pg8::gemm_phase<pg8::EpiStore, pg8::StaticOrder>(lds, g, S, E); }
            GRID_SYNC();
            for (int rep = 0; rep < REP_PREP; ++rep) {
            phase_gla_prep(a, lds);
            GRID_SYNC(); }
            for (int rep = 0; rep < REP_SCAN; ++rep) {
            phase_gla_scan(a, lds);
            GRID_SYNC(); }
            phase_gla_post(HB, PROJ, a.gla_norm_g);
            GRID_SYNC();
            { pg8::Gemm g{HB, WBO, MTOK, 2048, 2048, 2048, 2048, 0}; pg8::StaticOrder S; S.init(MTOK, 2048, G, (int)blockIdx.x);
              pg8::EpiRes E{xin, a.out, modL + 4096}; pg8::gemm_phase<pg8::EpiRes, pg8::StaticOrder>(lds, g, S, E); }
            GRID_SYNC();
        } else {
            { pg8::Gemm g{HB, WB, MTOK, 5120, 2048, 2048, 2048, 0}; pg8::StaticOrder S; S.init(MTOK, 5120, G, (int)blockIdx.x);
              pg8::EpiStore E{PROJ, 5120}; pg8::gemm_phase<pg8::EpiStore, pg8::StaticOrder>(lds, g, S, E); }
            GRID_SYNC();
            phase_qknorm_rope(PROJ, a.attn_qg, a.attn_kg, rc, rs);
            GRID_SYNC();
            for (int rep = 0; rep < REP_ATTN; ++rep) {
            for (int u = blockIdx.x; u < 2048; u += G) {
                const int bk = u >> 7, b = bk >> 2, kvh = bk & 3, hq = kvh * 4 + ((u >> 5) & 3), qb = u & 31;
                const size_t row0 = (size_t)b * SEQ + qb * 256;
                attn::attn_dense_body<attn::bf16>((const attn::bf16*)(PROJ + row0 * 5120 + hq * 128), (const attn::bf16*)(PROJ + (size_t)b * SEQ * 5120 + 2048 + kvh * 128),
                    (const attn::bf16*)(PROJ + (size_t)b * SEQ * 5120 + 2560 + kvh * 128), PROJ + row0 * 5120 + 3072 + hq * 128, YB + row0 * 2048 + hq * 128, SEQ, (char*)lds_raw);
                __syncthreads();
            }
            GRID_SYNC(); }
            { pg8::Gemm g{YB, WBO, MTOK, 2048, 2048, 2048, 2048, 0}; pg8::StaticOrder S; S.init(MTOK, 2048, G, (int)blockIdx.x);
              pg8::EpiRes E{xin, a.out, modL + 4096}; pg8::gemm_phase<pg8::EpiRes, pg8::StaticOrder>(lds, g, S, E); }
            GRID_SYNC();
        }
    }
    phase_final_norm(a.out, a.final_g);
}

extern "C" void kernel_launch(void* const* d_in, const int* in_sizes, int n_in, void* d_out, int out_size, void* d_ws, size_t ws_size, hipStream_t stream) {
    static int grid = 0;
    if (grid == 0) {
        if (n_in != 22 || in_sizes[0] != MTOK * DM || out_size != MTOK * DM || ws_size < WS_END) {
            fprintf(stderr, "kernel_launch: unexpected shapes: n_in %d in0 %d out %d ws %zu (need %zu)\n", n_in, n_in > 0 ? in_sizes[0] : -1, out_size, ws_size, (size_t)WS_END); grid = -1; return; }
        int dev = 0, cus = 0, per_cu = 0;
        hipGetDevice(&dev); hipDeviceGetAttribute(&cus, hipDeviceAttributeMultiprocessorCount, dev);
        if (hipFuncSetAttribute((const void*)fwd_megakernel, hipFuncAttributeMaxDynamicSharedMemorySize, LDS_BYTES) != hipSuccess) { fprintf(stderr, "kernel_launch: hipFuncSetAttribute failed\n"); grid = -1; return; }
        if (hipOccupancyMaxActiveBlocksPerMultiprocessor(&per_cu, (const void*)fwd_megakernel, 512, LDS_BYTES) != hipSuccess || per_cu < 1) { fprintf(stderr, "kernel_launch: occupancy query gave %d\n", per_cu); per_cu = 1; }
        (void)hipGetLastError();
        grid = cus;
        fprintf(stderr, "kernel_launch: cus %d per_cu %d grid %d\n", cus, per_cu, grid);
    }
    if (grid < 0) return;
    Args a{};
    const float** p = (const float**)&a;
    for (int i = 0; i < 22; ++i) p[i] = (const float*)d_in[i];
    a.out = (float*)d_out; a.ws = (unsigned char*)d_ws;
    if (hipMemsetAsync((char*)d_ws + WS_BAR, 0, 16384, stream) != hipSuccess) { fprintf(stderr, "kernel_launch: memset of the barrier words failed\n"); return; }
    void* args[] = {&a};
    hipError_t e = hipLaunchCooperativeKernel((const void*)fwd_megakernel, dim3(grid), dim3(512), args, LDS_BYTES, stream);
    if (e != hipSuccess) fprintf(stderr, "kernel_launch: cooperative launch failed: %s (grid %d)\n", hipGetErrorString(e), grid);
}
```

Baseline: 8.891 ms.

## Batch row loads in norm phases, sliding-window pool, LDS-staged GLA prep

The norm, final-norm, qk-norm/rope and GLA post phases now have each wave load two rows before computing, so more memory requests are in flight. The pooling phase replaces the per-token window re-summation with a running sliding-window sum over 64-token runs. The GLA prep stages q/k tiles in LDS with coalesced 16-byte global loads and stores, and precomputes exp of the decay once per position. It also adds repeat macros meant for profiling. The cost is more register pressure and extra LDS barriers, and the running sum can pick up small rounding drift.

```diff
diff --git a/kernel.hip b/kernel.hip
--- a/kernel.hip
+++ b/kernel.hip
@@ -433,30 +433,46 @@
     }
 }
 __device__ __forceinline__ void phase_norm_mod(const float* x, const float* modL, bf16_t* hb) {
-    const int tid_ = opaque_tid(), lane = tid_ & 63, wave = __builtin_amdgcn_readfirstlane(tid_ >> 6), gw = blockIdx.x * 8 + wave, NGW = gridDim.x * 8; (void)wave; (void)gw; (void)NGW; (void)lane;
-    for (int m = gw; m < MTOK; m += NGW) {
-        const f32x4* xr = (const f32x4*)(x + (size_t)m * DM) + lane;
-        f32x4 v[8]; float s = 0.f;
-#pragma unroll
-        for (int j = 0; j < 8; ++j) { v[j] = xr[64 * j]; s += (v[j].x * v[j].x + v[j].y * v[j].y) + (v[j].z * v[j].z + v[j].w * v[j].w); }
-        const float rstd = __builtin_amdgcn_rsqf(wave_sum(s) * (1.f / DM) + NEPS);
-        const float* mp = modL + (size_t)(m / SEQ) * 6144;
-        u32x2* o8 = (u32x2*)(hb + (size_t)m * DM) + lane;
-#pragma unroll
-        for (int j = 0; j < 8; ++j) { const f32x4 sh = *((const f32x4*)mp + lane + 64 * j), sc = *((const f32x4*)(mp + 2048) + lane + 64 * j);
-            const f32x4 h = v[j] * rstd * (sc + 1.f) + sh; u32x2 w; w.x = cvt_pk_bf16(h.x, h.y); w.y = cvt_pk_bf16(h.z, h.w); o8[64 * j] = w; }
+    const int tid_ = opaque_tid(), lane = tid_ & 63, wave = __builtin_amdgcn_readfirstlane(tid_ >> 6), gw = blockIdx.x * 8 + wave, NGW = gridDim.x * 8;
+    for (int m = gw; m < MTOK; m += 2 * NGW) {
+        f32x4 v[2][8]; float s[2];
+#pragma unroll
+        for (int r = 0; r < 2; ++r) { const f32x4* xr = (const f32x4*)(x + (size_t)(m + r * NGW) * DM) + lane;
+#pragma unroll
+            for (int j = 0; j < 8; ++j) v[r][j] = xr[64 * j]; }
+#pragma unroll
+        for (int r = 0; r < 2; ++r) { float t = 0.f;
+#pragma unroll
+            for (int j = 0; j < 8; ++j) t += (v[r][j].x * v[r][j].x + v[r][j].y * v[r][j].y) + (v[r][j].z * v[r][j].z + v[r][j].w * v[r][j].w);
+            s[r] = t; }
+#pragma unroll
+        for (int r = 0; r < 2; ++r) { const int mm = m + r * NGW;
+            const float rstd = __builtin_amdgcn_rsqf(wave_sum(s[r]) * (1.f / DM) + NEPS);
+            const float* mp = modL + (size_t)(mm / SEQ) * 6144;
+            u32x2* o8 = (u32x2*)(hb + (size_t)mm * DM) + lane;
+#pragma unroll
+            for (int j = 0; j < 8; ++j) { const f32x4 sh = *((const f32x4*)mp + lane + 64 * j), sc = *((const f32x4*)(mp + 2048) + lane + 64 * j);
+                const f32x4 h = v[r][j] * rstd * (sc + 1.f) + sh; u32x2 w; w.x = cvt_pk_bf16(h.x, h.y); w.y = cvt_pk_bf16(h.z, h.w); o8[64 * j] = w; } }
     }
 }
 __device__ __forceinline__ void phase_final_norm(float* x, const float* g) {
-    const int tid_ = opaque_tid(), lane = tid_ & 63, wave = __builtin_amdgcn_readfirstlane(tid_ >> 6), gw = blockIdx.x * 8 + wave, NGW = gridDim.x * 8; (void)wave; (void)gw; (void)NGW; (void)lane;
-    for (int m = gw; m < MTOK; m += NGW) {
-        f32x4* xr = (f32x4*)(x + (size_t)m * DM) + lane;
-        f32x4 v[8]; float s = 0.f;
-#pragma unroll
-        for (int j = 0; j < 8; ++j) { v[j] = xr[64 * j]; s += (v[j].x * v[j].x + v[j].y * v[j].y) + (v[j].z * v[j].z + v[j].w * v[j].w); }
-        const float rstd = __builtin_amdgcn_rsqf(wave_sum(s) * (1.f / DM) + NEPS);
-#pragma unroll
-        for (int j = 0; j < 8; ++j) { const f32x4 gg = *((const f32x4*)g + lane + 64 * j); xr[64 * j] = v[j] * rstd * gg; }
+    const int tid_ = opaque_tid(), lane = tid_ & 63, wave = __builtin_amdgcn_readfirstlane(tid_ >> 6), gw = blockIdx.x * 8 + wave, NGW = gridDim.x * 8;
+    for (int m = gw; m < MTOK; m += 2 * NGW) {
+        f32x4 v[2][8]; float s[2];
+#pragma unroll
+        for (int r = 0; r < 2; ++r) { const f32x4* xr = (const f32x4*)(x + (size_t)(m + r * NGW) * DM) + lane;
+#pragma unroll
+            for (int j = 0; j < 8; ++j) v[r][j] = xr[64 * j]; }
+#pragma unroll
+        for (int r = 0; r < 2; ++r) { float t = 0.f;
+#pragma unroll
+            for (int j = 0; j < 8; ++j) t += (v[r][j].x * v[r][j].x + v[r][j].y * v[r][j].y) + (v[r][j].z * v[r][j].z + v[r][j].w * v[r][j].w);
+            s[r] = t; }
+#pragma unroll
+        for (int r = 0; r < 2; ++r) { f32x4* xr = (f32x4*)(x + (size_t)(m + r * NGW) * DM) + lane;
+            const float rstd = __builtin_amdgcn_rsqf(wave_sum(s[r]) * (1.f / DM) + NEPS);
+#pragma unroll
+            for (int j = 0; j < 8; ++j) { const f32x4 gg = *((const f32x4*)g + lane + 64 * j); xr[64 * j] = v[r][j] * rstd * gg; } }
     }
 }
 __device__ __forceinline__ void phase_mod(const Args& a, LAS unsigned char* lds, float* mod) {
@@ -500,41 +516,51 @@
         rc[idx] = co; rs[idx] = si;
     }
 }
+__device__ __forceinline__ void acc8(float (&s)[8], const u32x4 w, const float f) {
+    s[0] += f * bf_lo(w.x); s[1] += f * bf_hi(w.x); s[2] += f * bf_lo(w.y); s[3] += f * bf_hi(w.y); s[4] += f * bf_lo(w.z); s[5] += f * bf_hi(w.z); s[6] += f * bf_lo(w.w); s[7] += f * bf_hi(w.w); }
 __device__ __forceinline__ void phase_pool(const bf16_t* proj  , bf16_t* pooled) {
-    const int tid_ = opaque_tid(), lane = tid_ & 63, wave = __builtin_amdgcn_readfirstlane(tid_ >> 6), gw = blockIdx.x * 8 + wave, NGW = gridDim.x * 8; (void)wave; (void)gw; (void)NGW; (void)lane;
-    for (int m = gw; m < MTOK; m += NGW) {
-        const int t = m & (SEQ - 1); const bf16_t* base = proj + (size_t)(m - t) * 4096;
-#pragma unroll
-        for (int j = 0; j < 4; ++j) {
-            const int half = 1 << j, lo = (t - half) > 0 ? (t - half) : 0, hi = (t + half) < SEQ ? (t + half) : SEQ, c = (j * 64 + lane) * 8;
-            float s[8];
-#pragma unroll
-            for (int q = 0; q < 8; ++q) s[q] = 0.f;
-            for (int r = lo; r < hi; ++r) { const u32x4 w = *(const u32x4*)(base + (size_t)r * 4096 + c);
-                s[0] += bf_lo(w.x); s[1] += bf_hi(w.x); s[2] += bf_lo(w.y); s[3] += bf_hi(w.y); s[4] += bf_lo(w.z); s[5] += bf_hi(w.z); s[6] += bf_lo(w.w); s[7] += bf_hi(w.w); }
-            const u32x4 u = *(const u32x4*)(base + (size_t)t * 4096 + c); const float ic = 1.f / (float)(hi - lo);
-            u32x4 o; o.x = cvt_pk_bf16(s[0] * ic - bf_lo(u.x), s[1] * ic - bf_hi(u.x)); o.y = cvt_pk_bf16(s[2] * ic - bf_lo(u.y), s[3] * ic - bf_hi(u.y));
-            o.z = cvt_pk_bf16(s[4] * ic - bf_lo(u.z), s[5] * ic - bf_hi(u.z)); o.w = cvt_pk_bf16(s[6] * ic - bf_lo(u.w), s[7] * ic - bf_hi(u.w));
-            *(u32x4*)(pooled + (size_t)m * 2048 + c) = o;
+    const int tid_ = opaque_tid(), lane = tid_ & 63, wave = __builtin_amdgcn_readfirstlane(tid_ >> 6), gw = blockIdx.x * 8 + wave, NGW = gridDim.x * 8;
+    for (int unit = gw; unit < (MTOK / 64) * 4; unit += NGW) {
+        const int run = unit >> 2, j = unit & 3, half = 1 << j, m0 = run * 64, t0 = m0 & (SEQ - 1), c = (j * 64 + lane) * 8;
+        const bf16_t* base = proj + (size_t)(m0 - t0) * 4096 + c; bf16_t* outp = pooled + (size_t)(m0 - t0) * 2048 + c;
+        float S[8];
+#pragma unroll
+        for (int q = 0; q < 8; ++q) S[q] = 0.f;
+        { const int lo = (t0 - half) > 0 ? (t0 - half) : 0, hi = (t0 + half) < SEQ ? (t0 + half) : SEQ;
+          for (int r = lo; r < hi; ++r) acc8(S, *(const u32x4*)(base + (size_t)r * 4096), 1.f); }
+#pragma unroll 4
+        for (int tt = 0; tt < 64; ++tt) {
+            const int t = t0 + tt, lo = (t - half) > 0 ? (t - half) : 0, hi = (t + half) < SEQ ? (t + half) : SEQ;
+            const int ra = (t + half) < SEQ ? (t + half) : (SEQ - 1), rs = (t - half) > 0 ? (t - half) : 0;
+            const float fa = (t + half) < SEQ ? 1.f : 0.f, fs = (t - half) >= 0 ? -1.f : 0.f;
+            const u32x4 u = *(const u32x4*)(base + (size_t)t * 4096), wa = *(const u32x4*)(base + (size_t)ra * 4096), ws = *(const u32x4*)(base + (size_t)rs * 4096);
+            const float ic = 1.f / (float)(hi - lo);
+            u32x4 o; o.x = cvt_pk_bf16(S[0] * ic - bf_lo(u.x), S[1] * ic - bf_hi(u.x)); o.y = cvt_pk_bf16(S[2] * ic - bf_lo(u.y), S[3] * ic - bf_hi(u.y));
+            o.z = cvt_pk_bf16(S[4] * ic - bf_lo(u.z), S[5] * ic - bf_hi(u.z)); o.w = cvt_pk_bf16(S[6] * ic - bf_lo(u.w), S[7] * ic - bf_hi(u.w));
+            *(u32x4*)(outp + (size_t)t * 2048) = o;
+            acc8(S, wa, fa); acc8(S, ws, fs);
         }
     }
 }
 __device__ __forceinline__ void phase_qknorm_rope(bf16_t* proj, const float* qg, const float* kg, const float* rc, const float* rs) {
-    const int tid_ = opaque_tid(), lane = tid_ & 63, wave = __builtin_amdgcn_readfirstlane(tid_ >> 6), gw = blockIdx.x * 8 + wave, NGW = gridDim.x * 8; (void)wave; (void)gw; (void)NGW; (void)lane;
+    const int tid_ = opaque_tid(), lane = tid_ & 63, wave = __builtin_amdgcn_readfirstlane(tid_ >> 6), gw = blockIdx.x * 8 + wave, NGW = gridDim.x * 8;
     const float q0 = qg[2 * lane], q1 = qg[2 * lane + 1], k0 = kg[2 * lane], k1 = kg[2 * lane + 1];
-    for (int m = gw; m < MTOK; m += NGW) {
-        const int t = m & (SEQ - 1); const float co = rc[t * 64 + lane], si = rs[t * 64 + lane];
-        unsigned* row = (unsigned*)(proj + (size_t)m * 5120) + lane;
-        unsigned w[20];
-#pragma unroll
-        for (int h = 0; h < 20; ++h) w[h] = row[h * 64];
-#pragma unroll
-        for (int h = 0; h < 20; ++h) {
-            const float x0 = bf_lo(w[h]), x1 = bf_hi(w[h]);
-            const float rstd = __builtin_amdgcn_rsqf(wave_sum(x0 * x0 + x1 * x1) * (1.f / 128.f) + NEPS);
-            const float y0 = x0 * rstd * (h < 16 ? q0 : k0), y1 = x1 * rstd * (h < 16 ? q1 : k1);
-            row[h * 64] = cvt_pk_bf16(y0 * co - y1 * si, y0 * si + y1 * co);
-        }
+    for (int m = gw; m < MTOK; m += 2 * NGW) {
+        unsigned w[2][20]; float co[2], si[2];
+#pragma unroll
+        for (int r = 0; r < 2; ++r) { const int mm = m + r * NGW, t = mm & (SEQ - 1); co[r] = rc[t * 64 + lane]; si[r] = rs[t * 64 + lane];
+            const unsigned* row = (const unsigned*)(proj + (size_t)mm * 5120) + lane;
+#pragma unroll
+            for (int h = 0; h < 20; ++h) w[r][h] = row[h * 64]; }
+#pragma unroll
+        for (int r = 0; r < 2; ++r) { unsigned* row = (unsigned*)(proj + (size_t)(m + r * NGW) * 5120) + lane;
+#pragma unroll
+            for (int h = 0; h < 20; ++h) {
+                const float x0 = bf_lo(w[r][h]), x1 = bf_hi(w[r][h]);
+                const float rstd = __builtin_amdgcn_rsqf(wave_sum(x0 * x0 + x1 * x1) * (1.f / 128.f) + NEPS);
+                const float y0 = x0 * rstd * (h < 16 ? q0 : k0), y1 = x1 * rstd * (h < 16 ? q1 : k1);
+                row[h * 64] = cvt_pk_bf16(y0 * co[r] - y1 * si[r], y0 * si[r] + y1 * co[r]);
+            } }
     }
 }
 
@@ -553,47 +579,73 @@
         *(f32x4*)rp = acc0; *(f32x4*)(rp + 16) = acc1;
     }
 }
-__device__ __forceinline__ void phase_gla_prep(const Args& a, LAS unsigned char* lds) {
+__device__ __forceinline__ bf16_t f2bf1(float v) { return (bf16_t)(cvt_pk_bf16(v, 0.f) & 0xffffu); }
+template <int dir> __device__ __forceinline__ void gla_prep_body(const Args& a, LAS unsigned char* lds, const int tid) {
+    constexpr int G1_QI = 8192, G1_KI = 8192 + 32768, G1_OUT = 8192 + 65536;
     LAS float* rl = (LAS float*)lds;
-    const int tid = opaque_tid(), dir = __builtin_amdgcn_readfirstlane(tid >> 8), d = tid & 255;
+    const LAS bf16_t* qi = (const LAS bf16_t*)(lds + G1_QI); const LAS bf16_t* ki = (const LAS bf16_t*)(lds + G1_KI); LAS bf16_t* ob = (LAS bf16_t*)(lds + G1_OUT);
+    const int d = tid & 255;
     const bf16_t* proj = (const bf16_t*)(a.ws + WS_PROJ); const float* R = (const float*)(a.ws + WS_R); float* DL = (float*)(a.ws + WS_DL);
-    bf16_t* QT = (bf16_t*)(a.ws + WS_QKK) + (size_t)dir * MTOK * 1024; bf16_t* KT = (bf16_t*)(a.ws + WS_QKK + 128 * MiB) + (size_t)dir * MTOK * 1024;
-    bf16_t* KH = (bf16_t*)(a.ws + WS_QKK + 256 * MiB);
+    bf16_t* QT = (bf16_t*)(a.ws + WS_QKK); bf16_t* KT = (bf16_t*)(a.ws + WS_QKK + 128 * MiB); bf16_t* KH = (bf16_t*)(a.ws + WS_QKK + 256 * MiB);
     const float* w2 = dir ? a.gla_bwd_w2 : a.gla_fwd_w2; const float* bs = dir ? a.gla_bwd_b : a.gla_fwd_b;
+    u32x4 pq[4], pk[4]; f32x4 pr;
+    const unsigned ltoff = ((unsigned)(tid >> 5) * 6144u + (unsigned)(tid & 31) * 8u) * 2u, stoff = ((unsigned)(tid >> 5) * 1024u + (unsigned)(tid & 31) * 8u) * 2u;
+#define G1_LOAD(u_) do { const int b_ = (u_) >> 9, cc_ = ((u_) >> 2) & 127, h_ = (u_) & 3; const size_t tok0_ = (size_t)b_ * SEQ + cc_ * 64; \
+        _Pragma("unroll") for (int i_ = 0; i_ < 4; ++i_) { const char* p_ = (const char*)(proj + (tok0_ + 16 * i_) * 6144 + h_ * 256); pq[i_] = *(const u32x4*)(p_ + ltoff); pk[i_] = *(const u32x4*)(p_ + 2048 + ltoff); } \
+        pr = *(const f32x4*)(R + tok0_ * 32 + tid * 4); } while (0)
     for (int u = blockIdx.x; u < 2048; u += gridDim.x) {
+        G1_LOAD(u);
         const int b = u >> 9, cc = (u >> 2) & 127, h = u & 3, col = h * 256 + d; const size_t tok0 = (size_t)b * SEQ + cc * 64;
-        *(LAS f32x4*)(rl + tid * 4) = *(const f32x4*)(R + tok0 * 32 + tid * 4);
+#pragma unroll
+        for (int i = 0; i < 4; ++i) { const int idx = tid + 512 * i; *(LAS u32x4*)(lds + G1_QI + idx * 16) = pq[i]; *(LAS u32x4*)(lds + G1_KI + idx * 16) = pk[i]; }
+        *(LAS f32x4*)(rl + tid * 4) = pr;
         float w2c[16];
 #pragma unroll
         for (int c = 0; c < 16; ++c) w2c[c] = w2[c * 1024 + col];
         const float bias = bs[col];
         __syncthreads();
-        float bb[64]; float run = 0.f;
+        float eb[64]; float run = 0.f;
 #pragma unroll
         for (int i = 0; i < 64; ++i) { const int t = dir ? 63 - i : i; float z = bias;
 #pragma unroll
             for (int c4 = 0; c4 < 4; ++c4) { const f32x4 rv = *(const LAS f32x4*)(rl + t * 32 + dir * 16 + c4 * 4);
                 z += rv.x * w2c[c4 * 4] + rv.y * w2c[c4 * 4 + 1] + rv.z * w2c[c4 * 4 + 2] + rv.w * w2c[c4 * 4 + 3]; }
             const float ls = fminf(z, 0.f) - __logf(1.f + __expf(-fabsf(z)));
-            run += ls * 0.0625f; bb[i] = run; }
-        const float blast = run;
+            run += ls * 0.0625f; eb[i] = __expf(run); if ((i & 3) == 3) asm volatile("" ::: "memory"); }
+        const float ebl = eb[63];
+#pragma unroll
+        for (int i = 0; i < 64; ++i) { const int t = dir ? 63 - i : i; ob[(dir * 64 + t) * 256 + d] = f2bf1(bf2f(qi[t * 256 + d]) * 0.0625f * eb[i]); if ((i & 7) == 7) asm volatile("" ::: "memory"); }
+        __syncthreads();
+#pragma unroll
+        for (int i = 0; i < 8; ++i) { char* p = (char*)(QT + (size_t)(i >> 2) * MTOK * 1024 + (tok0 + 16 * (i & 3)) * 1024 + h * 256);
+            *(u32x4*)(p + stoff) = *(const LAS u32x4*)(lds + G1_OUT + (tid + 512 * i) * 16); }
+        __syncthreads();
         bf16_t* khp = KH + ((((size_t)dir * 4 + b) * 128 + cc) * 4 + h) * (256 * 64) + (size_t)d * 64;
 #pragma unroll
         for (int gi = 0; gi < 8; ++gi) {
             float kh[8];
 #pragma unroll
             for (int q = 0; q < 8; ++q) { const int i = gi * 8 + q, t = dir ? 63 - i : i;
-                const float qv = bf2f(proj[(tok0 + t) * 6144 + col]), kv = bf2f(proj[(tok0 + t) * 6144 + 1024 + col]);
-                QT[(tok0 + t) * 1024 + col] = f2bf(qv * 0.0625f * __expf(bb[i])); KT[(tok0 + t) * 1024 + col] = f2bf(kv * __expf(-bb[i]));
-                kh[q] = kv * __expf(blast - bb[i]); }
+                const float ktv = bf2f(ki[t * 256 + d]) * __builtin_amdgcn_rcpf(eb[i]);
+                ob[(dir * 64 + t) * 256 + d] = f2bf1(ktv); kh[q] = ktv * ebl; }
             u32x4 o;
             if (dir) { o.x = cvt_pk_bf16(kh[7], kh[6]); o.y = cvt_pk_bf16(kh[5], kh[4]); o.z = cvt_pk_bf16(kh[3], kh[2]); o.w = cvt_pk_bf16(kh[1], kh[0]); }
             else     { o.x = cvt_pk_bf16(kh[0], kh[1]); o.y = cvt_pk_bf16(kh[2], kh[3]); o.z = cvt_pk_bf16(kh[4], kh[5]); o.w = cvt_pk_bf16(kh[6], kh[7]); }
             *(u32x4*)(khp + (dir ? 56 - gi * 8 : gi * 8)) = o;
+            asm volatile("" ::: "memory");
         }
-        DL[(((size_t)dir * 4 + b) * 128 + cc) * 1024 + col] = __expf(blast);
+        DL[(((size_t)dir * 4 + b) * 128 + cc) * 1024 + col] = ebl;
         __syncthreads();
-    }
+#pragma unroll
+        for (int i = 0; i < 8; ++i) { char* p = (char*)(KT + (size_t)(i >> 2) * MTOK * 1024 + (tok0 + 16 * (i & 3)) * 1024 + h * 256);
+            *(u32x4*)(p + stoff) = *(const LAS u32x4*)(lds + G1_OUT + (tid + 512 * i) * 16); }
+        __syncthreads();
+    }
+#undef G1_LOAD
+}
+__device__ __forceinline__ void phase_gla_prep(const Args& a, LAS unsigned char* lds) {
+    const int tid = opaque_tid();
+    if (__builtin_amdgcn_readfirstlane(tid >> 8)) gla_prep_body<1>(a, lds, tid); else gla_prep_body<0>(a, lds, tid);
 }
 constexpr int SC_PQ = 528, SC_PS = 144;
 constexpr int SC_QT = 0, SC_KT = SC_QT + 64 * SC_PQ, SC_KH = SC_KT + 64 * SC_PQ, SC_VT = SC_KH + 256 * SC_PS, SC_ST = SC_VT + 64 * SC_PS, SC_AM = SC_ST + 64 * SC_PQ, SC_DL = SC_AM + 64 * SC_PS, SC_END = SC_DL + 1024;
@@ -680,24 +732,31 @@
     }
 }
 __device__ __forceinline__ void phase_gla_post(bf16_t* hb, const bf16_t* proj, const float* ng) {
-    const int tid_ = opaque_tid(), lane = tid_ & 63, wave = __builtin_amdgcn_readfirstlane(tid_ >> 6), gw = blockIdx.x * 8 + wave, NGW = gridDim.x * 8; (void)wave; (void)gw; (void)NGW; (void)lane;
+    const int tid_ = opaque_tid(), lane = tid_ & 63, wave = __builtin_amdgcn_readfirstlane(tid_ >> 6), gw = blockIdx.x * 8 + wave, NGW = gridDim.x * 8;
     float g8[8];
 #pragma unroll
     for (int q = 0; q < 8; ++q) g8[q] = ng[lane * 8 + q];
-    for (int m = gw; m < MTOK; m += NGW) {
-#pragma unroll
-        for (int hh = 0; hh < 4; ++hh) { const int c = hh * 512 + lane * 8;
-            const u32x4 wf = *(const u32x4*)(hb + (size_t)m * 2048 + c), wb = *(const u32x4*)(proj + (size_t)m * 6144 + c), wg = *(const u32x4*)(proj + (size_t)m * 6144 + 4096 + c);
-            float o[8] = {bf_lo(wf.x) + bf_lo(wb.x), bf_hi(wf.x) + bf_hi(wb.x), bf_lo(wf.y) + bf_lo(wb.y), bf_hi(wf.y) + bf_hi(wb.y), bf_lo(wf.z) + bf_lo(wb.z), bf_hi(wf.z) + bf_hi(wb.z), bf_lo(wf.w) + bf_lo(wb.w), bf_hi(wf.w) + bf_hi(wb.w)};
-            const float g[8] = {bf_lo(wg.x), bf_hi(wg.x), bf_lo(wg.y), bf_hi(wg.y), bf_lo(wg.z), bf_hi(wg.z), bf_lo(wg.w), bf_hi(wg.w)};
-            float s = 0.f;
-#pragma unroll
-            for (int q = 0; q < 8; ++q) s += o[q] * o[q];
-            const float rstd = __builtin_amdgcn_rsqf(wave_sum(s) * (1.f / 512.f) + NEPS);
-#pragma unroll
-            for (int q = 0; q < 8; ++q) o[q] = o[q] * rstd * g8[q] * silu_f(g[q]);
-            u32x4 w; w.x = cvt_pk_bf16(o[0], o[1]); w.y = cvt_pk_bf16(o[2], o[3]); w.z = cvt_pk_bf16(o[4], o[5]); w.w = cvt_pk_bf16(o[6], o[7]);
-            *(u32x4*)(hb + (size_t)m * 2048 + c) = w; }
+    for (int m = gw; m < MTOK; m += 2 * NGW) {
+        u32x4 wf[2][4], wb[2][4], wg[2][4];
+#pragma unroll
+        for (int r = 0; r < 2; ++r) { const size_t mm = (size_t)(m + r * NGW);
+#pragma unroll
+            for (int hh = 0; hh < 4; ++hh) { const int c = hh * 512 + lane * 8;
+                wf[r][hh] = *(const u32x4*)(hb + mm * 2048 + c); wb[r][hh] = *(const u32x4*)(proj + mm * 6144 + c); wg[r][hh] = *(const u32x4*)(proj + mm * 6144 + 4096 + c); } }
+#pragma unroll
+        for (int r = 0; r < 2; ++r) { const size_t mm = (size_t)(m + r * NGW);
+#pragma unroll
+            for (int hh = 0; hh < 4; ++hh) { const int c = hh * 512 + lane * 8; const u32x4 f = wf[r][hh], bk = wb[r][hh], gg = wg[r][hh];
+                float o[8] = {bf_lo(f.x) + bf_lo(bk.x), bf_hi(f.x) + bf_hi(bk.x), bf_lo(f.y) + bf_lo(bk.y), bf_hi(f.y) + bf_hi(bk.y), bf_lo(f.z) + bf_lo(bk.z), bf_hi(f.z) + bf_hi(bk.z), bf_lo(f.w) + bf_lo(bk.w), bf_hi(f.w) + bf_hi(bk.w)};
+                const float g[8] = {bf_lo(gg.x), bf_hi(gg.x), bf_lo(gg.y), bf_hi(gg.y), bf_lo(gg.z), bf_hi(gg.z), bf_lo(gg.w), bf_hi(gg.w)};
+                float s = 0.f;
+#pragma unroll
+                for (int q = 0; q < 8; ++q) s += o[q] * o[q];
+                const float rstd = __builtin_amdgcn_rsqf(wave_sum(s) * (1.f / 512.f) + NEPS);
+#pragma unroll
+                for (int q = 0; q < 8; ++q) o[q] = o[q] * rstd * g8[q] * silu_f(g[q]);
+                u32x4 w; w.x = cvt_pk_bf16(o[0], o[1]); w.y = cvt_pk_bf16(o[2], o[3]); w.z = cvt_pk_bf16(o[4], o[5]); w.w = cvt_pk_bf16(o[6], o[7]);
+                *(u32x4*)(hb + mm * 2048 + c) = w; } }
     }
 }
 
@@ -771,6 +830,42 @@
 }
 
 
+#ifndef NLAYERS
+#define NLAYERS 4
+#endif
+#ifndef REP_ATTN
+#define REP_ATTN 1
+#endif
+#ifndef REP_SCAN
+#define REP_SCAN 1
+#endif
+#ifndef REP_PREP
+#define REP_PREP 1
+#endif
+#ifndef REP_GEMM0
+#define REP_GEMM0 1
+#endif
+#ifndef REP_POOL
+#define REP_POOL 1
+#endif
+#ifndef REP_SYNC
+#define REP_SYNC 0
+#endif
+#ifndef REP_GRP
+#define REP_GRP 1
+#endif
+#ifndef REP_OUT0
+#define REP_OUT0 1
+#endif
+#ifndef REP_PRO
+#define REP_PRO 1
+#endif
+#ifndef REP_LOWRANK
+#define REP_LOWRANK 1
+#endif
+#ifndef REP_NORM
+#define REP_NORM 1
+#endif
 constexpr int LDS_BYTES = 160 * 1024;
 static_assert(SC_END <= LDS_BYTES - 64 && (int)attn::SHM_ATTN <= LDS_BYTES && pg8::STAGE_BYTES <= LDS_BYTES, "LDS map");
 
@@ -788,48 +883,19 @@
     bf16_t* WB = (bf16_t*)(a.ws + WS_WB); bf16_t* WBG = (bf16_t*)(a.ws + WS_WB + 16 * MiB); bf16_t* WBO = (bf16_t*)(a.ws + WS_WB + 24 * MiB);
     bf16_t* HB = (bf16_t*)(a.ws + WS_HB); bf16_t* PROJ = (bf16_t*)(a.ws + WS_PROJ); bf16_t* YB = (bf16_t*)(a.ws + WS_QKK);
 
+    for (int rep = 0; rep < REP_PRO; ++rep) {
     phase_mod(a, lds, mod);
     __syncthreads();
     phase_rope_table(rc, rs);
     phase_weights(a, 0, lds);
-    CG_SYNC();
-
-#ifndef NLAYERS
-#define NLAYERS 4
-#endif
-#ifndef REP_ATTN
-#define REP_ATTN 1
-#endif
-#ifndef REP_SCAN
-#define REP_SCAN 1
-#endif
-#ifndef REP_PREP
-#define REP_PREP 1
-#endif
-#ifndef REP_GEMM0
-#define REP_GEMM0 1
-#endif
-#ifndef REP_POOL
-#define REP_POOL 1
-#endif
-#ifndef REP_SYNC
-#define REP_SYNC 0
-#endif
-#ifndef REP_GRP
-#define REP_GRP 1
-#endif
-#ifndef REP_OUT0
-#define REP_OUT0 1
-#endif
-#ifndef REP_NORM
-#define REP_NORM 1
-#endif
+    if (rep == 0) CG_SYNC(); else GRID_SYNC(); }
+
     for (int rep = 0; rep < REP_SYNC; ++rep) GRID_SYNC();
     for (int L = 0; L < NLAYERS; ++L) {
         const int kind = L % 3, j = L / 3;
         const float* xin = (L == 0) ? a.x : a.out;
         const float* modL = mod + (size_t)L * 4 * 6144;
-        if (L > 0) phase_weights(a, L, lds);
+        if (L > 0) for (int rep = 0; rep < REP_PRO; ++rep) { phase_weights(a, L, lds); if (rep) GRID_SYNC(); }
         for (int rep = 0; rep < REP_NORM; ++rep) {
         phase_norm_mod(xin, modL, HB);
         GRID_SYNC(); }
@@ -850,7 +916,7 @@
               pg8::EpiRes E{xin, a.out, modL + 4096}; pg8::gemm_phase<pg8::EpiRes, pg8::StaticOrder>(lds, g, S, E); }
             GRID_SYNC(); }
         } else if (kind == 1) {
-            phase_gla_lowrank(HB, (const bf16_t*)(a.ws + WS_W1T), (float*)(a.ws + WS_R));
+            for (int rep = 0; rep < REP_LOWRANK; ++rep) phase_gla_lowrank(HB, (const bf16_t*)(a.ws + WS_W1T), (float*)(a.ws + WS_R));
             { pg8::Gemm g{HB, WB, MTOK, 6144, 2048, 2048, 2048, 0}; pg8::StaticOrder S; S.init(MTOK, 6144, G, (int)blockIdx.x);
               pg8::EpiStore E{PROJ, 6144}; pg8::gemm_phase<pg8::EpiStore, pg8::StaticOrder>(lds, g, S, E); }
             GRID_SYNC();
```

New measurement: 8.424 ms. -5.3%, faster.
